# Optimization experiments

Hardware: AMD Instinct MI355X
Metric: run time of the kernel (lower is better)

## Reference

```python
"""Hybrid bidirectional encoder trunk (DEPTH layers), applied to two request groups with shared weights.

Each layer = [parallel token-mixer sub-layer] then [conv-gated-MLP sub-layer], both post-norm DeepNorm
residuals x <- LN(alpha*x + (1+gate_c)*f(adaLN_c(x))).
Token-mixer sub-layer: one combined input projection whose columns feed
  A) bidirectional multi-scale retention (chunkwise recurrent, separate learned decays per direction)
  B) multi-head latent attention (low-rank q and kv compression, decoupled shared rotary key)
  plus two per-channel sigmoid merge gates; each branch projected to D_MODEL, gated sum, one output projection.
Inputs:  x_prompt (BATCH, SEQ, D_MODEL), x_sample (DEC_BATCH, DEC_SEQ, D_MODEL),
         c_prompt (BATCH, D_MODEL), c_sample (DEC_BATCH, D_MODEL), stacked per-layer weights (DEPTH, ...).
Outputs: (y_prompt (BATCH, SEQ, D_MODEL), y_sample (DEC_BATCH, DEC_SEQ, D_MODEL)).
"""
import jax, jax.numpy as jnp
from jax import lax

D_MODEL = 1024
BATCH = 16
SEQ = 2048
DEPTH = 4
DEC_BATCH = 8
DEC_SEQ = 2048

RET_HEADS = 4
RET_QK_DIM = 128
RET_V_DIM = 256
RET_QK_W = RET_HEADS * RET_QK_DIM
RET_V_W = RET_HEADS * RET_V_DIM
RET_CHUNK = 128
MLA_HEADS = 8
MLA_NOPE = 128
MLA_ROPE = 64
MLA_V = 128
Q_LORA = 256
KV_LORA = 128
MLA_QK = MLA_NOPE + MLA_ROPE
MLA_V_W = MLA_HEADS * MLA_V
Q_BLOCK = 128
IN_SPLITS = (RET_QK_W, RET_QK_W, RET_V_W, RET_V_W, Q_LORA, KV_LORA, MLA_ROPE, D_MODEL, D_MODEL)
IN_WIDTH = sum(IN_SPLITS)
D_FF = 2816
CONV_W = 3
ROPE_THETA = 10000.0
LN_EPS = 1e-5
RMS_EPS = 1e-6
DEEPNORM_ALPHA = (2.0 * DEPTH) ** 0.25
DEEPNORM_BETA = (8.0 * DEPTH) ** -0.25


def _layernorm(x):
    xf = x.astype(jnp.float32)
    mu = jnp.mean(xf, axis=-1, keepdims=True)
    xc = xf - mu
    var = jnp.mean(xc * xc, axis=-1, keepdims=True)
    return (xc * lax.rsqrt(var + LN_EPS)).astype(x.dtype)


def _rmsnorm(x, g):
    xf = x.astype(jnp.float32)
    y = xf * lax.rsqrt(jnp.mean(xf * xf, axis=-1, keepdims=True) + RMS_EPS)
    return y.astype(x.dtype) * g


def _rope_tables(seq, dim):
    inv = 1.0 / (ROPE_THETA ** (jnp.arange(0, dim, 2, dtype=jnp.float32) / dim))
    ang = jnp.arange(seq, dtype=jnp.float32)[:, None] * inv[None, :]
    return jnp.cos(ang), jnp.sin(ang)


def _apply_rope(x, cos, sin):
    extra = x.ndim - 3
    c = cos.reshape(cos.shape[0], *([1] * extra), cos.shape[-1])
    s = sin.reshape(sin.shape[0], *([1] * extra), sin.shape[-1])
    xf = x.astype(jnp.float32)
    x1, x2 = jnp.split(xf, 2, axis=-1)
    return jnp.concatenate([x1 * c - x2 * s, x2 * c + x1 * s], axis=-1).astype(x.dtype)


def _retention_one_direction(q, k, v, log_gamma, strict):
    B, S, H, DK = q.shape
    DV = v.shape[-1]
    C = RET_CHUNK
    N = S // C
    qc = q.reshape(B, N, C, H, DK)
    kc = k.reshape(B, N, C, H, DK)
    vc = v.reshape(B, N, C, H, DV)
    idx = jnp.arange(C, dtype=jnp.float32)
    diff = idx[:, None] - idx[None, :]
    keep = (diff > 0) if strict else (diff >= 0)
    decay = jnp.where(keep[None], jnp.exp(log_gamma[:, None, None] * jnp.maximum(diff, 0.0)[None]), 0.0)
    scores = jnp.einsum('bnqhd,bnkhd->bnhqk', qc, kc) * decay[None, None]
    intra = jnp.einsum('bnhqk,bnkhe->bnqhe', scores, vc)
    q_decay = jnp.exp(log_gamma[None, :] * (idx[:, None] + 1.0))
    k_decay = jnp.exp(log_gamma[None, :] * (C - 1.0 - idx)[:, None])
    chunk_decay = jnp.exp(log_gamma * C)
    kv_chunk = jnp.einsum('bnchd,bnche->nbhde', kc * k_decay[None, None, :, :, None], vc)

    def step(state, kv_n):
        return chunk_decay[None, :, None, None] * state + kv_n, state

    _, states = lax.scan(step, jnp.zeros((B, H, DK, DV), jnp.float32), kv_chunk)
    cross = jnp.einsum('bnchd,nbhde->bnche', qc * q_decay[None, None, :, :, None], states)
    return (intra + cross).reshape(B, S, H, DV)


def _bidirectional_retention(q, k, v, decay_fwd, decay_bwd):
    dt = v.dtype
    qf, kf, vf = q.astype(jnp.float32), k.astype(jnp.float32), v.astype(jnp.float32)
    lg_f = jnp.log(jax.nn.sigmoid(decay_fwd.astype(jnp.float32)))
    lg_b = jnp.log(jax.nn.sigmoid(decay_bwd.astype(jnp.float32)))
    o_f = _retention_one_direction(qf, kf, vf, lg_f, False)
    o_b = jnp.flip(_retention_one_direction(jnp.flip(qf, 1), jnp.flip(kf, 1), jnp.flip(vf, 1), lg_b, True), 1)
    return (o_f + o_b).astype(dt)


def _mla_attention(q_nope, q_rope, k_nope, k_rope, v):
    B, S, H, _ = q_nope.shape
    NB = S // Q_BLOCK
    scale = MLA_QK ** -0.5

    def blockify(t):
        return jnp.moveaxis(t.reshape(B, NB, Q_BLOCK, *t.shape[2:]), 1, 0)

    def one_block(args):
        qn, qr = args
        s = jnp.einsum('bqhd,bkhd->bhqk', qn, k_nope) + jnp.einsum('bqhr,bkr->bhqk', qr, k_rope)
        p = jax.nn.softmax(s.astype(jnp.float32) * scale, axis=-1).astype(v.dtype)
        return jnp.einsum('bhqk,bkhe->bqhe', p, v)

    out = lax.map(one_block, (blockify(q_nope), blockify(q_rope)))
    return jnp.moveaxis(out, 0, 1).reshape(B, S, H * MLA_V)


def _dwconv3(a, w, b):
    ap = jnp.pad(a, ((0, 0), (1, 1), (0, 0)))
    return ap[:, :-2] * w[0] + ap[:, 1:-1] * w[1] + ap[:, 2:] * w[2] + b


def _encoder_layer(x, c, w_ada, b_ada, w_in, ret_decay_fwd, ret_decay_bwd, ret_gn_g, w_ret_o,
                   q_norm_g, kv_norm_g, w_uq, w_uk, w_uv, w_mla_o, w_out, ln1_g, ln1_b,
                   w_up, conv_w, conv_b, w_down, ln2_g, ln2_b):
    B, S, D = x.shape
    ada = jax.nn.silu(c) @ w_ada + b_ada
    sh1, sc1, g1, sh2, sc2, g2 = jnp.split(ada[:, None, :], 6, axis=-1)
    cos_r, sin_r = _rope_tables(S, RET_QK_DIM)
    cos_m, sin_m = _rope_tables(S, MLA_ROPE)

    h = _layernorm(x) * (1.0 + sc1) + sh1
    proj = h @ w_in
    offs, acc = [], 0
    for w in IN_SPLITS[:-1]:
        acc += w
        offs.append(acc)
    rq, rk, rv, rg, dq, dkv, kr, gA, gB = jnp.split(proj, offs, axis=-1)

    rq = _apply_rope(rq.reshape(B, S, RET_HEADS, RET_QK_DIM), cos_r, sin_r)
    rk = _apply_rope(rk.reshape(B, S, RET_HEADS, RET_QK_DIM), cos_r, sin_r) * (RET_QK_DIM ** -0.5)
    rv = rv.reshape(B, S, RET_HEADS, RET_V_DIM)
    ro = _bidirectional_retention(rq, rk, rv, ret_decay_fwd, ret_decay_bwd)
    ro = _layernorm(ro).reshape(B, S, RET_V_W) * ret_gn_g
    y_a = (jax.nn.silu(rg) * ro) @ w_ret_o

    cq = _rmsnorm(dq, q_norm_g)
    qm = (cq @ w_uq).reshape(B, S, MLA_HEADS, MLA_QK)
    q_nope, q_rope = qm[..., :MLA_NOPE], _apply_rope(qm[..., MLA_NOPE:], cos_m, sin_m)
    ckv = _rmsnorm(dkv, kv_norm_g)
    k_nope = (ckv @ w_uk).reshape(B, S, MLA_HEADS, MLA_NOPE)
    v_m = (ckv @ w_uv).reshape(B, S, MLA_HEADS, MLA_V)
    k_rope = _apply_rope(kr, cos_m, sin_m)
    y_b = _mla_attention(q_nope, q_rope, k_nope, k_rope, v_m) @ w_mla_o

    merged = jax.nn.sigmoid(gA) * y_a + jax.nn.sigmoid(gB) * y_b
    f = merged @ w_out
    x = _layernorm(DEEPNORM_ALPHA * x + (1.0 + g1) * f) * ln1_g + ln1_b

    h = _layernorm(x) * (1.0 + sc2) + sh2
    a, bgate = jnp.split(h @ w_up, 2, axis=-1)
    a = _dwconv3(a, conv_w, conv_b)
    y = (jax.nn.gelu(a, approximate=False) * bgate) @ w_down
    x = _layernorm(DEEPNORM_ALPHA * x + (1.0 + g2) * y) * ln2_g + ln2_b
    return x


def setup_inputs(seed: int = 0) -> dict:
    key = jax.random.key(seed)
    ks = jax.random.split(key, 32)
    nrm = lambda k, shp, s: jax.random.normal(k, shp, jnp.float32) * s
    L, D = DEPTH, D_MODEL
    base_decay = jnp.log(2.0 ** (5.0 + jnp.arange(RET_HEADS, dtype=jnp.float32)) - 1.0)
    return {
        "x_prompt": nrm(ks[0], (BATCH, SEQ, D), 1.0),
        "x_sample": nrm(ks[1], (DEC_BATCH, DEC_SEQ, D), 1.0),
        "c_prompt": nrm(ks[2], (BATCH, D), 1.0),
        "c_sample": nrm(ks[3], (DEC_BATCH, D), 1.0),
        "w_ada": nrm(ks[4], (L, D, 6 * D), 0.1 * D ** -0.5),
        "b_ada": nrm(ks[5], (L, 6 * D), 0.01),
        "w_in": nrm(ks[6], (L, D, IN_WIDTH), D ** -0.5),
        "ret_decay_fwd": base_decay[None] + nrm(ks[7], (L, RET_HEADS), 0.01),
        "ret_decay_bwd": base_decay[None] + nrm(ks[8], (L, RET_HEADS), 0.01),
        "ret_gn_g": 1.0 + nrm(ks[9], (L, RET_V_W), 0.01),
        "w_ret_o": nrm(ks[10], (L, RET_V_W, D), RET_V_W ** -0.5),
        "q_norm_g": 1.0 + nrm(ks[11], (L, Q_LORA), 0.01),
        "kv_norm_g": 1.0 + nrm(ks[12], (L, KV_LORA), 0.01),
        "w_uq": nrm(ks[13], (L, Q_LORA, MLA_HEADS * MLA_QK), Q_LORA ** -0.5),
        "w_uk": nrm(ks[14], (L, KV_LORA, MLA_HEADS * MLA_NOPE), KV_LORA ** -0.5),
        "w_uv": nrm(ks[15], (L, KV_LORA, MLA_V_W), KV_LORA ** -0.5),
        "w_mla_o": nrm(ks[16], (L, MLA_V_W, D), MLA_V_W ** -0.5),
        "w_out": nrm(ks[17], (L, D, D), DEEPNORM_BETA * D ** -0.5),
        "ln1_g": 1.0 + nrm(ks[18], (L, D), 0.01),
        "ln1_b": nrm(ks[19], (L, D), 0.01),
        "w_up": nrm(ks[20], (L, D, 2 * D_FF), D ** -0.5),
        "conv_w": nrm(ks[21], (L, CONV_W, D_FF), CONV_W ** -0.5),
        "conv_b": nrm(ks[22], (L, D_FF), 0.01),
        "w_down": nrm(ks[23], (L, D_FF, D), DEEPNORM_BETA * D_FF ** -0.5),
        "ln2_g": 1.0 + nrm(ks[24], (L, D), 0.01),
        "ln2_b": nrm(ks[25], (L, D), 0.01),
    }


def reference(x_prompt, x_sample, c_prompt, c_sample, w_ada, b_ada, w_in, ret_decay_fwd, ret_decay_bwd,
              ret_gn_g, w_ret_o, q_norm_g, kv_norm_g, w_uq, w_uk, w_uv, w_mla_o, w_out, ln1_g, ln1_b,
              w_up, conv_w, conv_b, w_down, ln2_g, ln2_b):
    params = (w_ada, b_ada, w_in, ret_decay_fwd, ret_decay_bwd, ret_gn_g, w_ret_o, q_norm_g, kv_norm_g,
              w_uq, w_uk, w_uv, w_mla_o, w_out, ln1_g, ln1_b, w_up, conv_w, conv_b, w_down, ln2_g, ln2_b)
    y_prompt, y_sample = x_prompt, x_sample
    for l in range(DEPTH):
        layer_params = [p[l] for p in params]
        y_prompt = _encoder_layer(y_prompt, c_prompt, *layer_params)
        y_sample = _encoder_layer(y_sample, c_sample, *layer_params)
    return (y_prompt, y_sample)
```

## Files before the change

### kernel.hip

```cpp
#include <hip/hip_runtime.h>
#include <hip/hip_cooperative_groups.h>
#include <cstdio>
#include <cstdint>
namespace cg = cooperative_groups;
namespace pg8 {
#define PG8_LAS __attribute__((address_space(3)))
typedef unsigned short bf16_t;
typedef short bf16x8 __attribute__((ext_vector_type(8)));
typedef float f32x4 __attribute__((ext_vector_type(4)));
typedef unsigned u32x4 __attribute__((ext_vector_type(4)));
constexpr int BM = 256, BK = 64, HALF = 128, HTB = HALF * BK * 2  , STAGE_BYTES = 8 * HTB, NXCD = 8, WGM = 8;

__host__ __device__ __forceinline__ int lds_byte(int r, int c) { const int st = (r >> 4) * 2 + (c >> 5), rr = r & 15, cc = c & 31, ob = rr * 64 + cc * 2; return st * 1024 + (ob ^ (((ob >> 9) & 1) << 5)); }
__host__ __device__ __forceinline__ void stage_rc(int b, int& R, int& C) { const int st = b / 1024, sb = b % 1024, swz = sb ^ (((sb >> 9) & 1) << 5); R = (st >> 1) * 16 + swz / 64; C = (st & 1) * 32 + (swz % 64) / 2; }
__host__ __device__ __forceinline__ int perm32(int rho) { const int n = rho >> 4, i = rho & 15; return 8 * (i >> 2) + 4 * n + (i & 3); }

struct Unit { int pm, pn; };
struct Gemm { const bf16_t* A; const bf16_t* Bt; int M, N, K; };

struct StaticOrder {
    int nM, nN, nwg, G, c;
    __host__ __device__ void init(int M, int N, int G_, int c_) { nM = M / BM; nN = N / BM; nwg = nM * nN; G = G_; c = c_; }
    __host__ __device__ bool next(int i, Unit& u) const {
        const long L = (long)i * G + c; if (L >= nwg) return false;
        int wgid = (int)L; { const int q = nwg / NXCD, r = nwg % NXCD, xcd = wgid % NXCD, off = wgid / NXCD; wgid = (xcd < r ? xcd * (q + 1) : r * (q + 1) + (xcd - r) * q) + off; }
        const int nig = WGM * nN, gid = wgid / nig, fm = gid * WGM, gsz = (nM - fm) < WGM ? (nM - fm) : WGM;
        u.pm = fm + ((wgid % nig) % gsz); u.pn = (wgid % nig) / gsz; return true;
    }
    __device__ __forceinline__ void a_ready(const Unit&) const {}
    __device__ __forceinline__ void done(const Unit&) const {}
};

__device__ __forceinline__ unsigned cvt_pk_bf16(float lo, float hi) { unsigned r; asm volatile("v_cvt_pk_bf16_f32 %0, %1, %2" : "=v"(r) : "v"(lo), "v"(hi)); return r; }
typedef float f32x2 __attribute__((ext_vector_type(2)));
__device__ __forceinline__ f32x2 gelu_pk(f32x2 v) {
    const f32x2 av = __builtin_elementwise_abs(v), d = av * 0.2316418882f + 1.0f;
    f32x2 t; t.x = __builtin_amdgcn_rcpf(d.x); t.y = __builtin_amdgcn_rcpf(d.y);
    f32x2 q = t * 0.5307027145f + (-0.7265760135f); q = q * t + 0.7107068705f; q = q * t + (-0.142248368f); q = q * t + 0.127414796f; q = q * t;
    const f32x2 s = (v * v) * (-0.72134752044f);
    f32x2 e; e.x = __builtin_amdgcn_exp2f(s.x); e.y = __builtin_amdgcn_exp2f(s.y);
    const f32x2 m = v * (q * e), r = v - m;
    f32x2 o; o.x = v.x < 0.f ? m.x : r.x; o.y = v.y < 0.f ? m.y : r.y; return o;
}

template <class Epi, class Sched, bool ALIGN_EPI = false, bool SP2 = false>
__device__ __forceinline__ void gemm_phase(PG8_LAS unsigned char* lds, const Gemm g, const Sched& S, const Epi& E) {
    int tid = threadIdx.x; asm volatile("" : "+v"(tid)); const int wid = __builtin_amdgcn_readfirstlane(tid >> 6), lane = tid & 63, wr = wid >> 2, wc = wid & 3, fr = lane & 15, fq = lane >> 4;
    const int K = g.K, nt = K / BK;
    unsigned voffA[2], voffB[2];
#pragma unroll
    for (int i = 0; i < 2; ++i) { int R, C; stage_rc(tid * 16 + i * 8192, R, C); const int Rb = Epi::PERM ? ((R & ~31) + perm32(R & 31)) : R;
        voffA[i] = (unsigned)(R * K + C) * 2u; voffB[i] = (unsigned)(Rb * K + C) * 2u; }
    const size_t kstep = (size_t)(BK * 2);
    const size_t hstep = (size_t)HALF * K * 2;
    const size_t tstep = 2 * hstep;
    const unsigned ldsw = (unsigned)wid * 1024u;
    const int aoff = lds_byte(wr * 64 + fr, fq * 8), boff = lds_byte(wc * 32 + fr, fq * 8);
#define PG8_SA(b, h) (((b) * 2 + (h)) * HTB)
#define PG8_SB(b, h) ((4 + (b) * 2 + (h)) * HTB)
#define PG8_STAGE(bufoff, gbase, voff) do { _Pragma("unroll") for (int _i = 0; _i < 2; ++_i) \
        __builtin_amdgcn_global_load_lds((const unsigned*)((const char*)(gbase) + (voff)[_i]), (PG8_LAS unsigned*)(lds + (bufoff) + ldsw + _i * 8192), 16, 0, 0); } while (0)
#define PG8_LDA(dst, b, h) do { _Pragma("unroll") for (int m = 0; m < 4; ++m) _Pragma("unroll") for (int k = 0; k < 2; ++k) dst[m][k] = *(const PG8_LAS bf16x8*)(lds + PG8_SA(b, h) + aoff + m * 2048 + k * 1024); } while (0)
#define PG8_LDB(dst, b, h) do { _Pragma("unroll") for (int n = 0; n < 2; ++n) _Pragma("unroll") for (int k = 0; k < 2; ++k) dst[n][k] = *(const PG8_LAS bf16x8*)(lds + PG8_SB(b, h) + boff + n * 2048 + k * 1024); } while (0)
#define PG8_MMA(ai, bj, At, Bt) do { __builtin_amdgcn_s_setprio(1); _Pragma("unroll") for (int m = 0; m < 4; ++m) _Pragma("unroll") for (int n = 0; n < 2; ++n) _Pragma("unroll") for (int k = 0; k < 2; ++k) \
        acc[ai][bj][m][n] = __builtin_amdgcn_mfma_f32_16x16x32_bf16(Bt[n][k], At[m][k], acc[ai][bj][m][n], 0, 0, 0); __builtin_amdgcn_s_setprio(0); } while (0)
#define PG8_WAIT_V(n) asm volatile("s_waitcnt vmcnt(" #n ")" ::: "memory")
#define PG8_WAIT_L(n) asm volatile("s_waitcnt lgkmcnt(" #n ")" ::: "memory")
#define PG8_BAR __builtin_amdgcn_s_barrier()
#define PG8_SCHED __builtin_amdgcn_sched_barrier(0)
    Unit cur, nxt; int ui = 0;
    if (!S.next(0, cur)) return;
    f32x4 acc[2][2][4][2];
#pragma unroll
    for (int a = 0; a < 2; ++a)
#pragma unroll
        for (int b = 0; b < 2; ++b)
#pragma unroll
            for (int m = 0; m < 4; ++m)
#pragma unroll
                for (int n = 0; n < 2; ++n) acc[a][b][m][n] = (f32x4){0.f, 0.f, 0.f, 0.f};
    bf16x8 At[4][2], B0[2][2], B1[2][2];
    const char* cA = (const char*)g.A + (size_t)cur.pm * tstep; const char* cB = (const char*)g.Bt + (size_t)cur.pn * tstep;
    S.a_ready(cur);
    if constexpr (SP2) {
        PG8_STAGE(PG8_SB(0, 0), cB, voffB); PG8_STAGE(PG8_SB(0, 1), cB + hstep, voffB); PG8_STAGE(PG8_SA(0, 0), cA, voffA); PG8_STAGE(PG8_SA(0, 1), cA + hstep, voffA);
        if (wr == 1) PG8_BAR;
        PG8_WAIT_V(2); PG8_BAR;
        PG8_STAGE(PG8_SB(1, 0), cB + kstep, voffB); PG8_STAGE(PG8_SA(1, 0), cA + kstep, voffA); PG8_STAGE(PG8_SB(1, 1), cB + hstep + kstep, voffB);
        PG8_WAIT_V(6); PG8_BAR;
    } else {
        PG8_STAGE(PG8_SB(0, 0), cB, voffB); PG8_STAGE(PG8_SA(0, 0), cA, voffA); PG8_STAGE(PG8_SB(0, 1), cB + hstep, voffB); PG8_STAGE(PG8_SA(0, 1), cA + hstep, voffA);
        if (wr == 1) PG8_BAR;
        PG8_WAIT_V(4); PG8_BAR;
        PG8_STAGE(PG8_SB(1, 0), cB + kstep, voffB); PG8_STAGE(PG8_SA(1, 0), cA + kstep, voffA); PG8_STAGE(PG8_SB(1, 1), cB + hstep + kstep, voffB);
        PG8_WAIT_V(6); PG8_BAR;
    }
    for (;;) {
        const bool has_next = S.next(ui + 1, nxt);
        const char* nA = has_next ? (const char*)g.A + (size_t)nxt.pm * tstep : cA; const char* nB = has_next ? (const char*)g.Bt + (size_t)nxt.pn * tstep : cB;
        for (int t = 0; t < nt; t += 2) {
            const bool last = (t == nt - 2);
            const char* a1 = cA + (size_t)(t + 1) * kstep;
            const char* a2 = last ? nA : cA + (size_t)(t + 2) * kstep; const char* b2 = last ? nB : cB + (size_t)(t + 2) * kstep;
            const char* a3 = a2 + kstep; const char* b3 = b2 + kstep;
            if (last && has_next) S.a_ready(nxt);
            if constexpr (SP2) {
            PG8_LDB(B0, 0, 0); PG8_LDB(B1, 0, 1); PG8_SCHED; PG8_LDA(At, 0, 0); PG8_STAGE(PG8_SA(1, 1), a1 + hstep, voffA);
            PG8_WAIT_V(8); PG8_WAIT_L(0); PG8_BAR; PG8_MMA(0, 0, At, B0); PG8_MMA(0, 1, At, B1); PG8_BAR; PG8_SCHED;
            PG8_LDA(At, 0, 1); PG8_STAGE(PG8_SB(0, 0), b2, voffB); PG8_STAGE(PG8_SB(0, 1), b2 + hstep, voffB); PG8_STAGE(PG8_SA(0, 0), a2, voffA);
            PG8_WAIT_V(8); PG8_WAIT_L(0); PG8_BAR; PG8_MMA(1, 0, At, B0); PG8_MMA(1, 1, At, B1); PG8_BAR; PG8_SCHED;
            PG8_LDB(B0, 1, 0); PG8_LDB(B1, 1, 1); PG8_SCHED; PG8_LDA(At, 1, 0); PG8_STAGE(PG8_SA(0, 1), a2 + hstep, voffA);
            PG8_WAIT_V(8); PG8_WAIT_L(0); PG8_BAR; PG8_MMA(0, 0, At, B0); PG8_MMA(0, 1, At, B1); PG8_BAR; PG8_SCHED;
            PG8_LDA(At, 1, 1); PG8_STAGE(PG8_SB(1, 0), b3, voffB); PG8_STAGE(PG8_SB(1, 1), b3 + hstep, voffB); PG8_STAGE(PG8_SA(1, 0), a3, voffA);
            PG8_WAIT_V(8); PG8_WAIT_L(0); PG8_BAR; PG8_MMA(1, 0, At, B0); PG8_MMA(1, 1, At, B1); PG8_BAR; PG8_SCHED;
            } else {
            PG8_LDB(B0, 0, 0); PG8_SCHED; PG8_LDA(At, 0, 0); PG8_STAGE(PG8_SA(1, 1), a1 + hstep, voffA);
            PG8_WAIT_L(8); PG8_BAR; PG8_WAIT_L(0); PG8_MMA(0, 0, At, B0); PG8_BAR; PG8_SCHED;
            PG8_LDB(B1, 0, 1); PG8_STAGE(PG8_SB(0, 0), b2, voffB);
            PG8_BAR; PG8_WAIT_L(0); PG8_MMA(0, 1, At, B1); PG8_BAR;
            PG8_LDA(At, 0, 1); PG8_STAGE(PG8_SA(0, 0), a2, voffA);
            PG8_BAR; PG8_WAIT_L(0); PG8_MMA(1, 0, At, B0); PG8_BAR; PG8_SCHED;
            PG8_STAGE(PG8_SB(0, 1), b2 + hstep, voffB);
            PG8_WAIT_V(6); PG8_BAR; PG8_MMA(1, 1, At, B1); PG8_BAR;
            PG8_LDB(B0, 1, 0); PG8_SCHED; PG8_LDA(At, 1, 0); PG8_STAGE(PG8_SA(0, 1), a2 + hstep, voffA);
            PG8_WAIT_L(8); PG8_BAR; PG8_WAIT_L(0); PG8_MMA(0, 0, At, B0); PG8_BAR; PG8_SCHED;
            PG8_LDB(B1, 1, 1); PG8_STAGE(PG8_SB(1, 0), b3, voffB);
            PG8_BAR; PG8_WAIT_L(0); PG8_MMA(0, 1, At, B1); PG8_BAR;
            PG8_LDA(At, 1, 1); PG8_STAGE(PG8_SA(1, 0), a3, voffA);
            PG8_BAR; PG8_WAIT_L(0); PG8_MMA(1, 0, At, B0); PG8_BAR; PG8_SCHED;
            PG8_STAGE(PG8_SB(1, 1), b3 + hstep, voffB);
            PG8_WAIT_V(6); PG8_BAR; PG8_MMA(1, 1, At, B1); PG8_BAR;
            }
        }
        if constexpr (ALIGN_EPI) { if (wr == 0) PG8_BAR; }
        if constexpr (!Epi::AFTER_DRAIN) { E(acc, cur, wr, wc, fr, fq); S.done(cur); }
        if (!has_next) break;
#pragma unroll
        for (int a = 0; a < 2; ++a)
#pragma unroll
            for (int b = 0; b < 2; ++b)
#pragma unroll
                for (int m = 0; m < 4; ++m)
#pragma unroll
                    for (int n = 0; n < 2; ++n) acc[a][b][m][n] = (f32x4){0.f, 0.f, 0.f, 0.f};
        cur = nxt; cA = nA; cB = nB; ++ui;
        if constexpr (ALIGN_EPI) { if (wr == 1) PG8_BAR; }
    }
    PG8_WAIT_V(0);
    if constexpr (!ALIGN_EPI) { if (wr == 0) PG8_BAR; }
    PG8_BAR;
    if constexpr (Epi::AFTER_DRAIN) { E.fused(acc, cur, wr, wc, fr, fq, lds, wid, lane); S.done(cur); }
#undef PG8_SA
#undef PG8_SB
#undef PG8_STAGE
#undef PG8_LDA
#undef PG8_LDB
#undef PG8_MMA
#undef PG8_WAIT_V
#undef PG8_WAIT_L
#undef PG8_BAR
#undef PG8_SCHED
}
}
namespace mk {
using pg8::bf16_t; using pg8::f32x4; using pg8::u32x4; using pg8::Unit; using pg8::f32x2;
typedef short bf16x8 __attribute__((ext_vector_type(8)));
typedef short s16x4 __attribute__((ext_vector_type(4)));
typedef float f32x16 __attribute__((ext_vector_type(16)));
#define LAS __attribute__((address_space(3)))

constexpr int DM = 1024, SEQ = 2048, NBATCH = 24, DEPTH = 4;
constexpr int GSEQ = 8, T = GSEQ * SEQ, NG = NBATCH / GSEQ;
constexpr int NIN = 5632, NUP = 5632, DFF = 2816;
constexpr float LN_EPS = 1e-5f, RMS_EPS = 1e-6f;
constexpr float ALPHA = 1.681792830507429f;
constexpr float QSCALE = 0.07216878364870322f * 1.4426950408889634f;
constexpr float RKSCALE = 0.08838834764831845f;
enum { I_XP = 0, I_XS, I_CP, I_CS, I_WADA, I_BADA, I_WIN, I_RDF, I_RDB, I_GN, I_WRETO, I_QNG, I_KVNG, I_WUQ, I_WUK, I_WUV, I_WMLAO, I_WOUT,
       I_LN1G, I_LN1B, I_WUP, I_CONVW, I_CONVB, I_WDOWN, I_LN2G, I_LN2B, N_INPUTS };
constexpr size_t MiB = 1u << 20;
constexpr size_t WS_ADA = 1 * MiB, WS_COSR = 4 * MiB, WS_SINR = 4 * MiB + 512 * 1024, WS_COSM = 5 * MiB, WS_SINM = 5 * MiB + 256 * 1024;
constexpr size_t WS_SSQQ = 5 * MiB + 512 * 1024, WS_SSQKV = 5 * MiB + 768 * 1024;
constexpr size_t WS_W = 6 * MiB;
constexpr size_t WO_IN = 0, WO_RETO = WO_IN + (size_t)NIN * 1024 * 2, WO_UQ = WO_RETO + 1024 * 1024 * 2, WO_UKV = WO_UQ + 1536 * 256 * 2,
                 WO_MLAO = WO_UKV + 2048 * 128 * 2, WO_OUT = WO_MLAO + 1024 * 1024 * 2, WO_UP = WO_OUT + 1024 * 1024 * 2, WO_DOWN = WO_UP + (size_t)NUP * 1024 * 2,
                 W_LAYER = WO_DOWN + (size_t)1024 * DFF * 2;
static_assert(W_LAYER * 4 <= 139 * MiB, "weights");
constexpr size_t WS_H = 145 * MiB, WS_QR = 177 * MiB, WS_KR = 193 * MiB, WS_VR = 209 * MiB, WS_GR = 241 * MiB, WS_DQ = 273 * MiB, WS_DKV = 281 * MiB, WS_KROPE = 285 * MiB,
                 WS_GA = 288 * MiB, WS_GB = 320 * MiB, WS_QN = 352 * MiB, WS_QRP = 384 * MiB, WS_KN = 400 * MiB, WS_VM = 432 * MiB, WS_RO = 464 * MiB, WS_END = 496 * MiB;
constexpr size_t WS_AO = WS_QN, WS_MG = WS_VR, WS_AB = 177 * MiB, WS_U = 353 * MiB;
static_assert(WS_AB + (size_t)T * NUP * 2 <= WS_U && WS_U + (size_t)T * DFF * 2 <= WS_END, "ffn overlay");
constexpr int LDS_BYTES = 147456;

__device__ __forceinline__ unsigned cvtpk(float lo, float hi) { unsigned r; asm volatile("v_cvt_pk_bf16_f32 %0, %1, %2" : "=v"(r) : "v"(lo), "v"(hi)); return r; }
__device__ __forceinline__ float bf2f(unsigned short b) { return __uint_as_float((unsigned)b << 16); }
__device__ __forceinline__ float bflo(unsigned w) { return __uint_as_float(w << 16); }
__device__ __forceinline__ float bfhi(unsigned w) { return __uint_as_float(w & 0xffff0000u); }
__device__ __forceinline__ float sigmoidf_(float x) { return 1.0f / (1.0f + __expf(-x)); }
__device__ __forceinline__ u32x4 pack8(const f32x4 a, const f32x4 b) { u32x4 w; w.x = cvtpk(a[0], a[1]); w.y = cvtpk(a[2], a[3]); w.z = cvtpk(b[0], b[1]); w.w = cvtpk(b[2], b[3]); return w; }
__device__ __forceinline__ void unpack8(const u32x4 w, f32x4& a, f32x4& b) { a = (f32x4){bflo(w.x), bfhi(w.x), bflo(w.y), bfhi(w.y)}; b = (f32x4){bflo(w.z), bfhi(w.z), bflo(w.w), bfhi(w.w)}; }
__device__ __forceinline__ float wave_sum(float v) {
#pragma unroll
    for (int o = 1; o < 64; o <<= 1) v += __shfl_xor(v, o);
    return v;
}
__device__ __forceinline__ void rope8(f32x4& v0, f32x4& v1, const f32x4 c, const f32x4 s) {
    float a, b;
    a = v0[0]; b = v0[1]; v0[0] = a * c[0] - b * s[0]; v0[1] = b * c[0] + a * s[0];
    a = v0[2]; b = v0[3]; v0[2] = a * c[1] - b * s[1]; v0[3] = b * c[1] + a * s[1];
    a = v1[0]; b = v1[1]; v1[0] = a * c[2] - b * s[2]; v1[1] = b * c[2] + a * s[2];
    a = v1[2]; b = v1[3]; v1[2] = a * c[3] - b * s[3]; v1[3] = b * c[3] + a * s[3];
}

struct EpiCommon { static constexpr bool PERM = true, AFTER_DRAIN = false; };

struct EpiIn : EpiCommon {
    unsigned char* ws;
    __device__ __forceinline__ void operator()(const f32x4 (&acc)[2][2][4][2], const Unit& u, int wr, int wc, int fr, int fq) const {
        const int pn = u.pn, cw = wc * 32 + 8 * fq;
        const float* cosR = (const float*)(ws + WS_COSR); const float* sinR = (const float*)(ws + WS_SINR);
        const float* cosM = (const float*)(ws + WS_COSM); const float* sinM = (const float*)(ws + WS_SINM);
#pragma unroll
        for (int ai = 0; ai < 2; ++ai)
#pragma unroll
            for (int m = 0; m < 4; ++m) {
                const int r = u.pm * 256 + ai * 128 + wr * 64 + m * 16 + fr, pos = r & (SEQ - 1);
                if (pn < 4) {
                    bf16_t* dst = (bf16_t*)(ws + (pn < 2 ? WS_QR : WS_KR)) + (size_t)r * 512 + (pn & 1) * 256 + cw;
                    const float sc = pn < 2 ? 1.0f : RKSCALE;
                    const f32x4 c = *(const f32x4*)(cosR + pos * 64 + (cw >> 1)), s = *(const f32x4*)(sinR + pos * 64 + (cw >> 1));
#pragma unroll
                    for (int bj = 0; bj < 2; ++bj) { f32x4 v0 = acc[ai][bj][m][0], v1 = acc[ai][bj][m][1]; rope8(v0, v1, c, s); v0 = v0 * sc; v1 = v1 * sc; *(u32x4*)(dst + bj * 128) = pack8(v0, v1); }
                } else if (pn < 8) {
                    bf16_t* dst = (bf16_t*)(ws + WS_VR) + (size_t)r * 1024 + (pn - 4) * 256 + cw;
#pragma unroll
                    for (int bj = 0; bj < 2; ++bj) *(u32x4*)(dst + bj * 128) = pack8(acc[ai][bj][m][0], acc[ai][bj][m][1]);
                } else if (pn < 12) {
                    bf16_t* dst = (bf16_t*)(ws + WS_GR) + (size_t)r * 1024 + (pn - 8) * 256 + cw;
#pragma unroll
                    for (int bj = 0; bj < 2; ++bj) { f32x4 v0 = acc[ai][bj][m][0], v1 = acc[ai][bj][m][1];
#pragma unroll
                        for (int e = 0; e < 4; ++e) { v0[e] = v0[e] * sigmoidf_(v0[e]); v1[e] = v1[e] * sigmoidf_(v1[e]); }
                        *(u32x4*)(dst + bj * 128) = pack8(v0, v1); }
                } else if (pn == 12) {
                    bf16_t* dst = (bf16_t*)(ws + WS_DQ) + (size_t)r * 256 + cw; float ss = 0.f;
#pragma unroll
                    for (int bj = 0; bj < 2; ++bj) { const f32x4 v0 = acc[ai][bj][m][0], v1 = acc[ai][bj][m][1];
                        ss += (v0[0] * v0[0] + v0[1] * v0[1]) + (v0[2] * v0[2] + v0[3] * v0[3]) + (v1[0] * v1[0] + v1[1] * v1[1]) + (v1[2] * v1[2] + v1[3] * v1[3]);
                        *(u32x4*)(dst + bj * 128) = pack8(v0, v1); }
                    ss += __shfl_xor(ss, 16); ss += __shfl_xor(ss, 32);
                    if (fq == 0) ((float*)(ws + WS_SSQQ))[(size_t)r * 4 + wc] = ss;
                } else if (pn == 13) {
                    { const f32x4 v0 = acc[ai][0][m][0], v1 = acc[ai][0][m][1];
                      float ss = (v0[0] * v0[0] + v0[1] * v0[1]) + (v0[2] * v0[2] + v0[3] * v0[3]) + (v1[0] * v1[0] + v1[1] * v1[1]) + (v1[2] * v1[2] + v1[3] * v1[3]);
                      *(u32x4*)((bf16_t*)(ws + WS_DKV) + (size_t)r * 128 + cw) = pack8(v0, v1);
                      ss += __shfl_xor(ss, 16); ss += __shfl_xor(ss, 32);
                      if (fq == 0) ((float*)(ws + WS_SSQKV))[(size_t)r * 4 + wc] = ss; }
                    if (wc < 2) { f32x4 v0 = acc[ai][1][m][0], v1 = acc[ai][1][m][1];
                      const f32x4 c = *(const f32x4*)(cosM + pos * 32 + (cw >> 1)), s = *(const f32x4*)(sinM + pos * 32 + (cw >> 1));
                      rope8(v0, v1, c, s); *(u32x4*)((bf16_t*)(ws + WS_KROPE) + (size_t)r * 64 + cw) = pack8(v0, v1); }
                } else {
                    bf16_t* dst = (bf16_t*)(ws + (pn < 18 ? WS_GA : WS_GB)) + (size_t)r * 1024 + ((pn - 14) & 3) * 256 + cw;
#pragma unroll
                    for (int bj = 0; bj < 2; ++bj) { f32x4 v0 = acc[ai][bj][m][0], v1 = acc[ai][bj][m][1];
#pragma unroll
                        for (int e = 0; e < 4; ++e) { v0[e] = sigmoidf_(v0[e]); v1[e] = sigmoidf_(v1[e]); }
                        *(u32x4*)(dst + bj * 128) = pack8(v0, v1); }
                }
                asm volatile("" ::: "memory");
            }
    }
};
struct EpiUQ : EpiCommon {
    unsigned char* ws;
    __device__ __forceinline__ void operator()(const f32x4 (&acc)[2][2][4][2], const Unit& u, int wr, int wc, int fr, int fq) const {
        const int pn = u.pn, cw = wc * 32 + 8 * fq;
        const float* cosM = (const float*)(ws + WS_COSM); const float* sinM = (const float*)(ws + WS_SINM);
#pragma unroll
        for (int ai = 0; ai < 2; ++ai)
#pragma unroll
            for (int m = 0; m < 4; ++m) {
                const int r = u.pm * 256 + ai * 128 + wr * 64 + m * 16 + fr, pos = r & (SEQ - 1);
                const f32x4 q4 = *(const f32x4*)((const float*)(ws + WS_SSQQ) + (size_t)r * 4);
                const float rs = rsqrtf(((q4[0] + q4[1]) + (q4[2] + q4[3])) * (1.0f / 256.0f) + RMS_EPS) * QSCALE;
                if (pn < 4) {
                    bf16_t* dst = (bf16_t*)(ws + WS_QN) + (size_t)r * 1024 + pn * 256 + cw;
#pragma unroll
                    for (int bj = 0; bj < 2; ++bj) *(u32x4*)(dst + bj * 128) = pack8(acc[ai][bj][m][0] * rs, acc[ai][bj][m][1] * rs);
                } else {
                    bf16_t* dst = (bf16_t*)(ws + WS_QRP) + (size_t)r * 512 + (pn - 4) * 256 + cw;
                    const int i0 = ((wc & 1) * 32 + 8 * fq) >> 1;
                    const f32x4 c = *(const f32x4*)(cosM + pos * 32 + i0), s = *(const f32x4*)(sinM + pos * 32 + i0);
#pragma unroll
                    for (int bj = 0; bj < 2; ++bj) { f32x4 v0 = acc[ai][bj][m][0], v1 = acc[ai][bj][m][1]; rope8(v0, v1, c, s); *(u32x4*)(dst + bj * 128) = pack8(v0 * rs, v1 * rs); }
                }
                asm volatile("" ::: "memory");
            }
    }
};
struct EpiUKV : EpiCommon {
    unsigned char* ws;
    __device__ __forceinline__ void operator()(const f32x4 (&acc)[2][2][4][2], const Unit& u, int wr, int wc, int fr, int fq) const {
        const int pn = u.pn, cw = wc * 32 + 8 * fq;
#pragma unroll
        for (int ai = 0; ai < 2; ++ai)
#pragma unroll
            for (int m = 0; m < 4; ++m) {
                const int r = u.pm * 256 + ai * 128 + wr * 64 + m * 16 + fr;
                const f32x4 q4 = *(const f32x4*)((const float*)(ws + WS_SSQKV) + (size_t)r * 4);
                const float rs = rsqrtf(((q4[0] + q4[1]) + (q4[2] + q4[3])) * (1.0f / 128.0f) + RMS_EPS);
                bf16_t* dst = (bf16_t*)(ws + (pn < 4 ? WS_KN : WS_VM)) + (size_t)r * 1024 + (pn & 3) * 256 + cw;
#pragma unroll
                for (int bj = 0; bj < 2; ++bj) *(u32x4*)(dst + bj * 128) = pack8(acc[ai][bj][m][0] * rs, acc[ai][bj][m][1] * rs);
                asm volatile("" ::: "memory");
            }
    }
};
template <bool FIRST> struct EpiMerge : EpiCommon {
    unsigned char* ws;
    __device__ __forceinline__ void operator()(const f32x4 (&acc)[2][2][4][2], const Unit& u, int wr, int wc, int fr, int fq) const {
        const int cw = u.pn * 256 + wc * 32 + 8 * fq;
#pragma unroll
        for (int ai = 0; ai < 2; ++ai)
#pragma unroll
            for (int m = 0; m < 4; ++m) {
                const size_t off = (size_t)(u.pm * 256 + ai * 128 + wr * 64 + m * 16 + fr) * 1024 + cw;
#pragma unroll
                for (int bj = 0; bj < 2; ++bj) {
                    f32x4 g0, g1; unpack8(*(const u32x4*)((const bf16_t*)(ws + (FIRST ? WS_GA : WS_GB)) + off + bj * 128), g0, g1);
                    f32x4 v0 = acc[ai][bj][m][0] * g0, v1 = acc[ai][bj][m][1] * g1;
                    bf16_t* dst = (bf16_t*)(ws + WS_MG) + off + bj * 128;
                    if (!FIRST) { f32x4 p0, p1; unpack8(*(const u32x4*)dst, p0, p1); v0 += p0; v1 += p1; }
                    *(u32x4*)dst = pack8(v0, v1);
                }
                asm volatile("" ::: "memory");
            }
    }
};
struct EpiRes : EpiCommon {
    float* x; const float* gate;
    __device__ __forceinline__ void operator()(const f32x4 (&acc)[2][2][4][2], const Unit& u, int wr, int wc, int fr, int fq) const {
        const int cw = u.pn * 256 + wc * 32 + 8 * fq;
        const float* gp = gate + (size_t)(u.pm >> 3) * 6144 + cw;
        f32x4 gg[2][2];
#pragma unroll
        for (int bj = 0; bj < 2; ++bj)
#pragma unroll
            for (int n = 0; n < 2; ++n) gg[bj][n] = *(const f32x4*)(gp + bj * 128 + 4 * n) + 1.0f;
#pragma unroll
        for (int ai = 0; ai < 2; ++ai)
#pragma unroll
            for (int m = 0; m < 4; ++m) {
                float* xp = x + (size_t)(u.pm * 256 + ai * 128 + wr * 64 + m * 16 + fr) * 1024 + cw;
#pragma unroll
                for (int bj = 0; bj < 2; ++bj)
#pragma unroll
                    for (int n = 0; n < 2; ++n) { f32x4* q = (f32x4*)(xp + bj * 128 + 4 * n); *q = *q * ALPHA + gg[bj][n] * acc[ai][bj][m][n]; }
                asm volatile("" ::: "memory");
            }
    }
};
struct EpiUp : EpiCommon {
    unsigned char* ws;
    __device__ __forceinline__ void operator()(const f32x4 (&acc)[2][2][4][2], const Unit& u, int wr, int wc, int fr, int fq) const {
        const int cw = u.pn * 256 + wc * 32 + 8 * fq;
#pragma unroll
        for (int ai = 0; ai < 2; ++ai)
#pragma unroll
            for (int m = 0; m < 4; ++m) {
                bf16_t* dst = (bf16_t*)(ws + WS_AB) + (size_t)(u.pm * 256 + ai * 128 + wr * 64 + m * 16 + fr) * NUP + cw;
#pragma unroll
                for (int bj = 0; bj < 2; ++bj) *(u32x4*)(dst + bj * 128) = pack8(acc[ai][bj][m][0], acc[ai][bj][m][1]);
            }
    }
};
#define SBAR() __builtin_amdgcn_sched_barrier(0)
__device__ __forceinline__ int crow(int r, int hi) { return (r & 3) + 8 * (r >> 2) + 4 * hi; }
__device__ __forceinline__ int v_st(int k, int c) { const int kk = (k & ~0xC) | ((k & 4) << 1) | ((k & 8) >> 1); return ((kk >> 3) * 4 + (c >> 5)) * 512 + ((kk & 7) * 32 + (c & 31)) * 2; }
__device__ __forceinline__ int v_rd_base(int lane) { return ((lane & 3) << 3) | (((lane >> 2) & 3) << 6) | (((lane >> 4) & 1) << 5) | (((lane >> 5) & 1) << 8); }
constexpr int v_rd_off(int d0, int ks, int half) { return d0 * 512 + ks * 4096 + half * 2048; }
template <int OFF> __device__ __forceinline__ s16x4 tr_read(int vb) {
    s16x4 r; asm volatile("ds_read_b64_tr_b16 %0, %1 offset:%2" : "=&v"(r) : "v"(vb), "i"(OFF) : "memory"); return r;
}
template <int D0> __device__ __forceinline__ void pv_one(f32x16& od, int vb, bf16x8 pa0, bf16x8 pa1, bf16x8 pa2, bf16x8 pa3) {
    const s16x4 l0 = tr_read<v_rd_off(D0, 0, 0)>(vb), h0 = tr_read<v_rd_off(D0, 0, 1)>(vb), l1 = tr_read<v_rd_off(D0, 1, 0)>(vb), h1 = tr_read<v_rd_off(D0, 1, 1)>(vb);
    const s16x4 l2 = tr_read<v_rd_off(D0, 2, 0)>(vb), h2 = tr_read<v_rd_off(D0, 2, 1)>(vb), l3 = tr_read<v_rd_off(D0, 3, 0)>(vb), h3 = tr_read<v_rd_off(D0, 3, 1)>(vb);
    asm volatile("s_waitcnt lgkmcnt(0)" ::: "memory"); SBAR();
#define PK(L, H) (bf16x8){L[0], L[1], L[2], L[3], H[0], H[1], H[2], H[3]}
    od = __builtin_amdgcn_mfma_f32_32x32x16_bf16(pa0, PK(l0, h0), od, 0, 0, 0);
    od = __builtin_amdgcn_mfma_f32_32x32x16_bf16(pa1, PK(l1, h1), od, 0, 0, 0);
    od = __builtin_amdgcn_mfma_f32_32x32x16_bf16(pa2, PK(l2, h2), od, 0, 0, 0);
    od = __builtin_amdgcn_mfma_f32_32x32x16_bf16(pa3, PK(l3, h3), od, 0, 0, 0);
#undef PK
}
__device__ __forceinline__ void pv_d0(f32x16* o, int vb, bf16x8 pa0, bf16x8 pa1, bf16x8 pa2, bf16x8 pa3) {
    pv_one<0>(o[0], vb, pa0, pa1, pa2, pa3); pv_one<1>(o[1], vb, pa0, pa1, pa2, pa3); pv_one<2>(o[2], vb, pa0, pa1, pa2, pa3); pv_one<3>(o[3], vb, pa0, pa1, pa2, pa3);
}
__device__ __forceinline__ void pack_p(const f32x16& p0, const f32x16& p1, bf16x8& pa0, bf16x8& pa1, bf16x8& pa2, bf16x8& pa3) {
#define PK4(P, BASE, OUT) do { unsigned a0 = cvtpk(P[BASE + 0], P[BASE + 1]), a1 = cvtpk(P[BASE + 2], P[BASE + 3]);   \
    unsigned b0 = cvtpk(P[BASE + 4], P[BASE + 5]), b1 = cvtpk(P[BASE + 6], P[BASE + 7]);                              \
    auto r0 = __builtin_amdgcn_permlane32_swap(a0, b0, false, false); auto r1 = __builtin_amdgcn_permlane32_swap(a1, b1, false, false); \
    u32x4 w = {r0[0], r1[0], r0[1], r1[1]}; OUT = *reinterpret_cast<bf16x8*>(&w); } while (0)
    PK4(p0, 0, pa0); PK4(p0, 8, pa1); PK4(p1, 0, pa2); PK4(p1, 8, pa3);
#undef PK4
}
constexpr float FA_THR = 11.5f;
__device__ __forceinline__ void partialSM(f32x16& p0, f32x16& p1, float& m_reg, float& alpha) {
    float pmax = p0[0];
#pragma unroll
    for (int r = 1; r < 16; ++r) pmax = fmaxf(pmax, p0[r]);
#pragma unroll
    for (int r = 0; r < 16; ++r) pmax = fmaxf(pmax, p1[r]);
    { auto rr = __builtin_amdgcn_permlane32_swap(__float_as_uint(pmax), __float_as_uint(pmax), false, false);
      pmax = fmaxf(__uint_as_float(rr[0]), __uint_as_float(rr[1])); }
    float mn;
    if (__builtin_expect(__all(pmax - m_reg <= FA_THR), 1)) { mn = m_reg; alpha = 1.f; }
    else { mn = fmaxf(m_reg, pmax); alpha = __builtin_amdgcn_exp2f(m_reg - mn); m_reg = mn; }
#pragma unroll
    for (int r = 0; r < 16; ++r) p0[r] = p0[r] - mn;
#pragma unroll
    for (int r = 0; r < 16; ++r) p1[r] = p1[r] - mn;
#pragma unroll
    for (int r = 0; r < 16; ++r) p0[r] = __builtin_amdgcn_exp2f(p0[r]);
}
__device__ __forceinline__ void finishSM(f32x16& p0, f32x16& p1, float alpha, float& l_reg, bf16x8& pa0, bf16x8& pa1, bf16x8& pa2, bf16x8& pa3) {
#pragma unroll
    for (int r = 0; r < 16; ++r) p1[r] = __builtin_amdgcn_exp2f(p1[r]);
    float ps = 0;
#pragma unroll
    for (int r = 0; r < 16; ++r) ps += p0[r];
#pragma unroll
    for (int r = 0; r < 16; ++r) ps += p1[r];
    { auto rr = __builtin_amdgcn_permlane32_swap(__float_as_uint(ps), __float_as_uint(ps), false, false);
      ps = __uint_as_float(rr[0]) + __uint_as_float(rr[1]); }
    l_reg = l_reg * alpha + ps;
    pack_p(p0, p1, pa0, pa1, pa2, pa3);
}
template <int HALF> __device__ __forceinline__ void decay_half(f32x16& p, float dbase, float lf2, float nlb2) {
#pragma unroll
    for (int r = 0; r < 16; ++r) { const float d = dbase - (float)((r & 3) + 8 * (r >> 2) + 32 * HALF); const float e = d * (d >= 0.f ? lf2 : nlb2); p[r] *= __builtin_amdgcn_exp2f(e); }
}

struct FaArgs {
    const bf16_t* Q1; const bf16_t* Q2; const bf16_t* K1; const bf16_t* K2; const bf16_t* V; bf16_t* O;
    int q0; float lf2, nlb2;
};
template <int MODE> __device__ __forceinline__ void flash_unit(const FaArgs& A, char* lds) {
    constexpr int ND0 = MODE == 0 ? 12 : 8, KROW = ND0 * 32, SHM_V = 64 * 256, SHM_K = 64 * KROW, SDEPTH = 1, NLD = MODE == 0 ? 5 : 4;
    constexpr int LDQ1 = MODE == 0 ? 1024 : 512, LDQ2 = 512, LDK1 = MODE == 0 ? 1024 : 512, LDK2 = 64, LDV = 1024, LDO = 1024;
    int tid = threadIdx.x; asm volatile("" : "+v"(tid)); const int wid = tid >> 6, lane = tid & 63, r32 = lane & 31, hi = lane >> 5;
    char* V_lds = lds; char* K_lds = lds + 2 * SHM_V;
    float* wsf = (float*)(lds + 2 * SHM_V + 2 * SHM_K) + wid * 64; float* li_l = wsf; float* al_l = wsf + 32;
#define KSWZ(row, colB) ((row) * KROW + ((colB) ^ (((row) & 7) << 4)))
    float m_reg = -1e30f, l_reg = 0.f; f32x16 o[4] = {}; bf16x8 qr[8];
    char* qs = lds + 2 * SHM_V + 2 * SHM_K + 2048 + tid * 16;
    {
        const long qrow = A.q0 + wid * 32 + r32;
        const bf16_t* Qw = A.Q1 + qrow * LDQ1 + hi * 8;
#pragma unroll
        for (int d0 = 0; d0 < 8; ++d0) qr[d0] = *reinterpret_cast<const bf16x8*>(Qw + d0 * 16);
        if constexpr (MODE == 0) {
            const bf16_t* Qw2 = A.Q2 + qrow * LDQ2 + hi * 8;
#pragma unroll
            for (int d0 = 0; d0 < 4; ++d0) *reinterpret_cast<bf16x8*>(qs + d0 * 8192) = *reinterpret_cast<const bf16x8*>(Qw2 + d0 * 16);
        }
    }
    const int sr = tid >> 4, sc = (tid & 15) * 8, vst0 = v_st(sr, sc), vst1 = v_st(32 + sr, sc);
    const int sr2 = tid >> 3, sc2 = (tid & 7) * 8;
    const int vb0 = (int)(uintptr_t)V_lds + v_rd_base(lane);
    struct { bf16x8 vs0, vs1, ks0, ks1, kr; } st_[SDEPTH];
#define SLOAD(i, k0) do { st_[i].vs0 = *(const bf16x8*)(A.V + (long)((k0) + sr) * LDV + sc); st_[i].vs1 = *(const bf16x8*)(A.V + (long)((k0) + 32 + sr) * LDV + sc); \
    st_[i].ks0 = *(const bf16x8*)(A.K1 + (long)((k0) + sr) * LDK1 + sc); st_[i].ks1 = *(const bf16x8*)(A.K1 + (long)((k0) + 32 + sr) * LDK1 + sc); \
    if constexpr (MODE == 0) st_[i].kr = *(const bf16x8*)(A.K2 + (long)((k0) + sr2) * LDK2 + sc2); } while (0)
#define SWRITE(b, i) do { *(bf16x8*)(V_lds + (b) * SHM_V + vst0) = st_[i].vs0; *(bf16x8*)(V_lds + (b) * SHM_V + vst1) = st_[i].vs1; \
    *(bf16x8*)(K_lds + (b) * SHM_K + KSWZ(sr, sc * 2)) = st_[i].ks0; *(bf16x8*)(K_lds + (b) * SHM_K + KSWZ(32 + sr, sc * 2)) = st_[i].ks1; \
    if constexpr (MODE == 0) *(bf16x8*)(K_lds + (b) * SHM_K + KSWZ(sr2, 256 + sc2 * 2)) = st_[i].kr; } while (0)
#define SWAIT() do { if constexpr (SDEPTH == 2) { if constexpr (NLD == 5) asm volatile("s_waitcnt vmcnt(5)" ::: "memory"); else asm volatile("s_waitcnt vmcnt(4)" ::: "memory"); } \
    else asm volatile("s_waitcnt vmcnt(0)" ::: "memory"); } while (0)
#define RESC(a) do { if constexpr (MODE == 0) { if (__any((a) < 1.f)) { if (hi == 0) al_l[r32] = (a); asm volatile("s_waitcnt lgkmcnt(0)" ::: "memory"); \
    _Pragma("unroll") for (int d = 0; d < 4; ++d) _Pragma("unroll") for (int r = 0; r < 16; ++r) o[d][r] *= al_l[crow(r, hi)]; } } } while (0)
#define QKT(P0, P1, KB) do { P0 = f32x16{}; P1 = f32x16{}; \
    _Pragma("unroll") for (int d0 = 0; d0 < 8; ++d0) { const int cb = (d0 * 16 + hi * 8) * 2; \
      const bf16x8 b0 = *reinterpret_cast<const bf16x8*>((KB) + KSWZ(r32, cb)); const bf16x8 b1 = *reinterpret_cast<const bf16x8*>((KB) + KSWZ(32 + r32, cb)); \
      P0 = __builtin_amdgcn_mfma_f32_32x32x16_bf16(b0, qr[d0], P0, 0, 0, 0); P1 = __builtin_amdgcn_mfma_f32_32x32x16_bf16(b1, qr[d0], P1, 0, 0, 0); } \
    if constexpr (MODE == 0) { _Pragma("unroll") for (int d0 = 0; d0 < 4; ++d0) { const int cb = ((8 + d0) * 16 + hi * 8) * 2; const bf16x8 qx = *reinterpret_cast<const bf16x8*>(qs + d0 * 8192); \
      const bf16x8 b0 = *reinterpret_cast<const bf16x8*>((KB) + KSWZ(r32, cb)); const bf16x8 b1 = *reinterpret_cast<const bf16x8*>((KB) + KSWZ(32 + r32, cb)); \
      P0 = __builtin_amdgcn_mfma_f32_32x32x16_bf16(b0, qx, P0, 0, 0, 0); P1 = __builtin_amdgcn_mfma_f32_32x32x16_bf16(b1, qx, P1, 0, 0, 0); } } } while (0)
    const float tq = (float)(A.q0 + wid * 32 + r32 - 4 * hi);
#define PARTIAL(P0, P1, AL, J) do { if constexpr (MODE == 0) partialSM(P0, P1, m_reg, AL); else decay_half<0>(P0, tq - (float)((J) * 64), A.lf2, A.nlb2); } while (0)
#define FINISH(P0, P1, AL, J) do { if constexpr (MODE == 0) finishSM(P0, P1, AL, l_reg, pa0, pa1, pa2, pa3); else { decay_half<1>(P1, tq - (float)((J) * 64), A.lf2, A.nlb2); pack_p(P0, P1, pa0, pa1, pa2, pa3); } } while (0)
    f32x16 pA0, pA1, pB0, pB1; float alA = 1.f, alB = 1.f; bf16x8 pa0, pa1, pa2, pa3; constexpr int NT = SEQ / 64;
    constexpr int SE = 0, SO = SDEPTH - 1;
    SLOAD(SE, 0); asm volatile("s_waitcnt vmcnt(0)" ::: "memory"); SWRITE(0, SE); __syncthreads();
    QKT(pA0, pA1, K_lds); PARTIAL(pA0, pA1, alA, 0);
    SLOAD(SO, 64); if constexpr (SDEPTH == 2) { SLOAD(SE, 128); }
    SWAIT(); SWRITE(1, SO); __syncthreads();
    for (int j = 1; j + 1 < NT; j += 2) {
        SBAR(); QKT(pB0, pB1, K_lds + SHM_K);
        FINISH(pA0, pA1, alA, j - 1); SBAR();
        SLOAD(SO, (j + SDEPTH) * 64); SBAR();
        pv_d0(o, vb0, pa0, pa1, pa2, pa3); PARTIAL(pB0, pB1, alB, j);
        __syncthreads(); SWAIT(); SWRITE(0, SE);
        RESC(alB); __syncthreads();
        SBAR(); QKT(pA0, pA1, K_lds);
        FINISH(pB0, pB1, alB, j); SBAR();
        if (SDEPTH == 1 || j + 3 < NT) SLOAD(SE, (j + 1 + SDEPTH) * 64); SBAR();
        pv_d0(o, vb0 + SHM_V, pa0, pa1, pa2, pa3); PARTIAL(pA0, pA1, alA, j + 1);
        __syncthreads(); SWAIT(); SWRITE(1, SO);
        RESC(alA); __syncthreads();
    }
    SBAR(); QKT(pB0, pB1, K_lds + SHM_K);
    FINISH(pA0, pA1, alA, NT - 2); SBAR();
    pv_d0(o, vb0, pa0, pa1, pa2, pa3); PARTIAL(pB0, pB1, alB, NT - 1);
    __syncthreads(); RESC(alB);
    FINISH(pB0, pB1, alB, NT - 1); SBAR();
    pv_d0(o, vb0 + SHM_V, pa0, pa1, pa2, pa3);
    float rli[16];
    if constexpr (MODE == 0) {
        if (hi == 0) li_l[r32] = l_reg; asm volatile("s_waitcnt lgkmcnt(0)" ::: "memory");
#pragma unroll
        for (int r = 0; r < 16; ++r) rli[r] = __builtin_amdgcn_rcpf(li_l[crow(r, hi)]);
    } else {
#pragma unroll
        for (int r = 0; r < 16; ++r) rli[r] = 1.f;
    }
    bf16_t* Ow = A.O + (long)(A.q0 + wid * 32) * LDO;
#pragma unroll
    for (int r = 0; r < 16; ++r) { const int orow = crow(r, hi);
#pragma unroll
        for (int d0 = 0; d0 < 4; ++d0) { const float v = o[d0][r] * rli[r]; Ow[(long)orow * LDO + d0 * 32 + r32] = (bf16_t)(cvtpk(v, v) & 0xffffu); } }
    __syncthreads();
#undef KSWZ
#undef SLOAD
#undef SWRITE
#undef SWAIT
#undef RESC
#undef QKT
#undef PARTIAL
#undef FINISH
}
__device__ __forceinline__ int map_col(int id, int n) {
    if (id == 0) {
        if (n < 1024) { const int j = n & 127; return (n & ~127) + (j & 1) * 64 + (j >> 1); }
        if (n < 3456) return n;
        if (n < 3520) { const int j = n - 3456; return 3456 + (j & 1) * 32 + (j >> 1); }
        if (n < 3584) return -1;
        return n - 64;
    }
    if (id == 2) {
        if (n < 1024) return (n >> 7) * 192 + (n & 127);
        const int j = n - 1024, h = j >> 6, jj = j & 63; return h * 192 + 128 + (jj & 1) * 32 + (jj >> 1);
    }
    return n;
}
__device__ __forceinline__ void transpose_item(const float* W, int K, int Nsrc, bf16_t* WT, int row_off, int nblk, int mapid, const float* rowscale, LAS float* scr, int item, int lane) {
    const int kb = item / nblk, nb = item % nblk, k0 = 64 * kb, n0 = 32 * nb;
    const int sc = map_col(mapid, n0 + (lane & 31));
#pragma unroll 8
    for (int i = 0; i < 32; ++i) { const int kk = 2 * i + (lane >> 5); float v = sc >= 0 ? W[(size_t)(k0 + kk) * Nsrc + sc] : 0.f; if (rowscale) v *= rowscale[k0 + kk]; scr[kk * 33 + (lane & 31)] = v; }
    asm volatile("s_waitcnt lgkmcnt(0)" ::: "memory");
    const int c = lane & 7;
#pragma unroll
    for (int j = 0; j < 4; ++j) { const int n = (lane >> 3) + 8 * j; const LAS float* s = scr + (8 * c) * 33 + n;
        u32x4 o; o.x = cvtpk(s[0 * 33], s[1 * 33]); o.y = cvtpk(s[2 * 33], s[3 * 33]); o.z = cvtpk(s[4 * 33], s[5 * 33]); o.w = cvtpk(s[6 * 33], s[7 * 33]);
        *(u32x4*)(WT + (size_t)(row_off + n0 + n) * K + k0 + 8 * c) = o; }
    asm volatile("s_waitcnt lgkmcnt(0)" ::: "memory");
}
struct KP { const float* in[N_INPUTS]; float* out; unsigned char* ws; int lo, hi; };

__device__ __forceinline__ void prologue(const KP& p, unsigned char* lds) {
    int tid = threadIdx.x; asm volatile("" : "+v"(tid)); int Gd = gridDim.x, cb_ = blockIdx.x; asm volatile("" : "+s"(Gd), "+s"(cb_)); const int lane = tid & 63, wave = tid >> 6, G = Gd;
    float* sl = (float*)lds;
    float* red = (float*)(lds + 98304);
    for (int u = cb_; u < DEPTH * 48; u += G) {
        const int l = u / 48, cb = u % 48;
        for (int i = tid; i < NBATCH * DM; i += 512) { const int b = i >> 10, k = i & 1023; const float c = b < 16 ? p.in[I_CP][b * DM + k] : p.in[I_CS][(b - 16) * DM + k]; sl[i] = c * sigmoidf_(c); }
        __syncthreads();
        const int col = cb * 128 + (tid & 127), kq = tid >> 7;
        const float* W = p.in[I_WADA] + (size_t)l * DM * 6144 + (size_t)(kq * 256) * 6144 + col;
        float acc[NBATCH];
#pragma unroll
        for (int b = 0; b < NBATCH; ++b) acc[b] = 0.f;
        for (int k = 0; k < 256; ++k) { const float w = W[(size_t)k * 6144];
#pragma unroll
            for (int b = 0; b < NBATCH; ++b) acc[b] = fmaf(sl[b * DM + kq * 256 + k], w, acc[b]); }
        if (kq > 0) {
#pragma unroll
            for (int b = 0; b < NBATCH; ++b) red[((kq - 1) * NBATCH + b) * 128 + (tid & 127)] = acc[b];
        }
        __syncthreads();
        if (kq == 0) { float* ada = (float*)(p.ws + WS_ADA) + (size_t)l * NBATCH * 6144; const float bias = p.in[I_BADA][l * 6144 + col];
#pragma unroll
            for (int b = 0; b < NBATCH; ++b) ada[(size_t)b * 6144 + col] = acc[b] + red[(0 * NBATCH + b) * 128 + tid] + red[(1 * NBATCH + b) * 128 + tid] + red[(2 * NBATCH + b) * 128 + tid] + bias; }
        __syncthreads();
    }
    { float* cosR = (float*)(p.ws + WS_COSR); float* sinR = (float*)(p.ws + WS_SINR); float* cosM = (float*)(p.ws + WS_COSM); float* sinM = (float*)(p.ws + WS_SINM);
      for (int i = cb_ * 512 + tid; i < SEQ * 96; i += G * 512) {
          const int pos = i / 96, j = i % 96; const bool isr = j < 64; const int idx = isr ? j : j - 64;
          const float inv = isr ? exp2f(-13.287712379549449f * (float)idx * (1.0f / 64.0f)) : exp2f(-13.287712379549449f * (float)idx * (1.0f / 32.0f));
          const float ang = (float)pos * inv;
          const double tr = (double)ang * 0.15915494309189535; const double fr = tr - floor(tr);
          const float a2 = (float)(fr * 6.283185307179586);
          const float cs = cosf(a2), sn = sinf(a2);
          if (isr) { cosR[pos * 64 + idx] = cs; sinR[pos * 64 + idx] = sn; } else { cosM[pos * 32 + idx] = cs; sinM[pos * 32 + idx] = sn; }
      } }
    LAS float* scr = (LAS float*)((LAS unsigned char*)lds + wave * 16384);
    constexpr int IT_IN = 16 * 176, IT_SQ = 16 * 32, IT_UQ = 4 * 48, IT_UK = 2 * 32, IT_UP = 16 * 176, IT_DN = 44 * 32;
    constexpr int IT_LAYER = IT_IN + 3 * IT_SQ + IT_UQ + 2 * IT_UK + IT_UP + IT_DN;
    const int gw = cb_ * 8 + wave, NGW = G * 8;
    for (int it = gw; it < DEPTH * IT_LAYER; it += NGW) {
        const int l = it / IT_LAYER; int r = it % IT_LAYER; unsigned char* wl = p.ws + WS_W + (size_t)l * W_LAYER;
        if (r < IT_IN) { transpose_item(p.in[I_WIN] + (size_t)l * 1024 * 5568, 1024, 5568, (bf16_t*)(wl + WO_IN), 0, 176, 0, nullptr, scr, r, lane); continue; } r -= IT_IN;
        if (r < IT_SQ) { transpose_item(p.in[I_WRETO] + (size_t)l * 1024 * 1024, 1024, 1024, (bf16_t*)(wl + WO_RETO), 0, 32, 1, nullptr, scr, r, lane); continue; } r -= IT_SQ;
        if (r < IT_UQ) { transpose_item(p.in[I_WUQ] + (size_t)l * 256 * 1536, 256, 1536, (bf16_t*)(wl + WO_UQ), 0, 48, 2, p.in[I_QNG] + l * 256, scr, r, lane); continue; } r -= IT_UQ;
        if (r < IT_UK) { transpose_item(p.in[I_WUK] + (size_t)l * 128 * 1024, 128, 1024, (bf16_t*)(wl + WO_UKV), 0, 32, 1, p.in[I_KVNG] + l * 128, scr, r, lane); continue; } r -= IT_UK;
        if (r < IT_UK) { transpose_item(p.in[I_WUV] + (size_t)l * 128 * 1024, 128, 1024, (bf16_t*)(wl + WO_UKV), 1024, 32, 1, p.in[I_KVNG] + l * 128, scr, r, lane); continue; } r -= IT_UK;
        if (r < IT_SQ) { transpose_item(p.in[I_WMLAO] + (size_t)l * 1024 * 1024, 1024, 1024, (bf16_t*)(wl + WO_MLAO), 0, 32, 1, nullptr, scr, r, lane); continue; } r -= IT_SQ;
        if (r < IT_SQ) { transpose_item(p.in[I_WOUT] + (size_t)l * 1024 * 1024, 1024, 1024, (bf16_t*)(wl + WO_OUT), 0, 32, 1, nullptr, scr, r, lane); continue; } r -= IT_SQ;
        if (r < IT_UP) { transpose_item(p.in[I_WUP] + (size_t)l * 1024 * 5632, 1024, 5632, (bf16_t*)(wl + WO_UP), 0, 176, 1, nullptr, scr, r, lane); continue; } r -= IT_UP;
        transpose_item(p.in[I_WDOWN] + (size_t)l * 2816 * 1024, 2816, 1024, (bf16_t*)(wl + WO_DOWN), 0, 32, 1, nullptr, scr, r, lane);
    }
}

template <int MODE> __device__ __forceinline__ void row_phase(const KP& p, int g, const float* lng, const float* lnb, const float* mod  ) {
    int tid = threadIdx.x; asm volatile("" : "+v"(tid)); int Gd = gridDim.x, cb_ = blockIdx.x; asm volatile("" : "+s"(Gd), "+s"(cb_)); const int lane = tid & 63, gw = cb_ * 8 + (tid >> 6), NGW = Gd * 8;
    bf16_t* H = (bf16_t*)(p.ws + WS_H);
    for (int r = gw; r < T; r += NGW) {
        const int gr = g * T + r, b = gr >> 11;
        float* xrow = p.out + (size_t)gr * DM;
        const float* src = MODE == 0 ? (gr < 16 * SEQ ? p.in[I_XP] + (size_t)gr * DM : p.in[I_XS] + (size_t)(gr - 16 * SEQ) * DM) : xrow;
        f32x4 v[4];
#pragma unroll
        for (int j = 0; j < 4; ++j) v[j] = *((const f32x4*)src + lane + 64 * j);
        if (MODE != 0) {
            float s = 0.f;
#pragma unroll
            for (int j = 0; j < 4; ++j) s += (v[j][0] + v[j][1]) + (v[j][2] + v[j][3]);
            const float mean = wave_sum(s) * (1.f / DM); float s2 = 0.f;
#pragma unroll
            for (int j = 0; j < 4; ++j) { v[j] = v[j] - mean; s2 += (v[j][0] * v[j][0] + v[j][1] * v[j][1]) + (v[j][2] * v[j][2] + v[j][3] * v[j][3]); }
            const float rstd = rsqrtf(wave_sum(s2) * (1.f / DM) + LN_EPS);
#pragma unroll
            for (int j = 0; j < 4; ++j) { const f32x4 gg = *((const f32x4*)lng + lane + 64 * j), bb = *((const f32x4*)lnb + lane + 64 * j); v[j] = v[j] * rstd * gg + bb; }
        }
#pragma unroll
        for (int j = 0; j < 4; ++j) *((f32x4*)xrow + lane + 64 * j) = v[j];
        if (mod) {
            float s = 0.f;
#pragma unroll
            for (int j = 0; j < 4; ++j) s += (v[j][0] + v[j][1]) + (v[j][2] + v[j][3]);
            const float mean = wave_sum(s) * (1.f / DM); float s2 = 0.f;
#pragma unroll
            for (int j = 0; j < 4; ++j) { v[j] = v[j] - mean; s2 += (v[j][0] * v[j][0] + v[j][1] * v[j][1]) + (v[j][2] * v[j][2] + v[j][3] * v[j][3]); }
            const float rstd = rsqrtf(wave_sum(s2) * (1.f / DM) + LN_EPS);
            const float* mb = mod + (size_t)b * 6144;
#pragma unroll
            for (int j = 0; j < 4; ++j) { const f32x4 sh = *((const f32x4*)mb + lane + 64 * j), sc = *((const f32x4*)(mb + 1024) + lane + 64 * j);
                const f32x4 h = v[j] * rstd * (sc + 1.0f) + sh;
                unsigned long long w = (unsigned long long)cvtpk(h[0], h[1]) | ((unsigned long long)cvtpk(h[2], h[3]) << 32);
                *((unsigned long long*)(H + (size_t)r * DM) + lane + 64 * j) = w; }
        }
    }
}
__device__ __forceinline__ void rogate_phase(const KP& p, const float* gn) {
    int tid = threadIdx.x; asm volatile("" : "+v"(tid)); int Gd = gridDim.x, cb_ = blockIdx.x; asm volatile("" : "+s"(Gd), "+s"(cb_)); const int lane = tid & 63, gw = cb_ * 8 + (tid >> 6), NGW = Gd * 8;
    bf16_t* RO = (bf16_t*)(p.ws + WS_RO); const bf16_t* GR = (const bf16_t*)(p.ws + WS_GR);
    const int c0 = (lane >> 4) * 256 + (lane & 15) * 8;
    for (int r = gw; r < T; r += NGW) {
        f32x4 a[4];
        unpack8(*(const u32x4*)(RO + (size_t)r * 1024 + c0), a[0], a[1]); unpack8(*(const u32x4*)(RO + (size_t)r * 1024 + c0 + 128), a[2], a[3]);
        float s = 0.f;
#pragma unroll
        for (int j = 0; j < 4; ++j) s += (a[j][0] + a[j][1]) + (a[j][2] + a[j][3]);
        s += __shfl_xor(s, 1); s += __shfl_xor(s, 2); s += __shfl_xor(s, 4); s += __shfl_xor(s, 8);
        const float mean = s * (1.f / 256.f); float s2 = 0.f;
#pragma unroll
        for (int j = 0; j < 4; ++j) { a[j] = a[j] - mean; s2 += (a[j][0] * a[j][0] + a[j][1] * a[j][1]) + (a[j][2] * a[j][2] + a[j][3] * a[j][3]); }
        s2 += __shfl_xor(s2, 1); s2 += __shfl_xor(s2, 2); s2 += __shfl_xor(s2, 4); s2 += __shfl_xor(s2, 8);
        const float rstd = rsqrtf(s2 * (1.f / 256.f) + LN_EPS);
#pragma unroll
        for (int hh = 0; hh < 2; ++hh) {
            f32x4 g0, g1; unpack8(*(const u32x4*)(GR + (size_t)r * 1024 + c0 + hh * 128), g0, g1);
            const f32x4 w0 = *(const f32x4*)(gn + c0 + hh * 128), w1 = *(const f32x4*)(gn + c0 + hh * 128 + 4);
            *(u32x4*)(RO + (size_t)r * 1024 + c0 + hh * 128) = pack8(a[2 * hh] * rstd * w0 * g0, a[2 * hh + 1] * rstd * w1 * g1);
        }
    }
}
__device__ __forceinline__ void conv_phase(const KP& p, const float* cw, const float* cb) {
    const bf16_t* AB = (const bf16_t*)(p.ws + WS_AB); bf16_t* U = (bf16_t*)(p.ws + WS_U);
    constexpr int CH = DFF / 8;
    int tid = threadIdx.x; asm volatile("" : "+v"(tid)); int Gd = gridDim.x, cb_ = blockIdx.x; asm volatile("" : "+s"(Gd), "+s"(cb_));
    for (int it = cb_ * 512 + tid; it < T * CH; it += Gd * 512) {
        const int r = it / CH, c = (it % CH) * 8, pos = r & (SEQ - 1);
        f32x4 a0, a1, t0, t1, acc0, acc1;
        { const f32x4 w0 = *(const f32x4*)(cw + DFF + c), w1 = *(const f32x4*)(cw + DFF + c + 4); unpack8(*(const u32x4*)(AB + (size_t)r * NUP + c), a0, a1);
          acc0 = a0 * w0 + *(const f32x4*)(cb + c); acc1 = a1 * w1 + *(const f32x4*)(cb + c + 4); }
        if (pos > 0) { const f32x4 w0 = *(const f32x4*)(cw + c), w1 = *(const f32x4*)(cw + c + 4); unpack8(*(const u32x4*)(AB + (size_t)(r - 1) * NUP + c), t0, t1); acc0 += t0 * w0; acc1 += t1 * w1; }
        if (pos < SEQ - 1) { const f32x4 w0 = *(const f32x4*)(cw + 2 * DFF + c), w1 = *(const f32x4*)(cw + 2 * DFF + c + 4); unpack8(*(const u32x4*)(AB + (size_t)(r + 1) * NUP + c), t0, t1); acc0 += t0 * w0; acc1 += t1 * w1; }
        unpack8(*(const u32x4*)(AB + (size_t)r * NUP + DFF + c), t0, t1);
        const f32x2 g0 = pg8::gelu_pk((f32x2){acc0[0], acc0[1]}), g1 = pg8::gelu_pk((f32x2){acc0[2], acc0[3]}), g2 = pg8::gelu_pk((f32x2){acc1[0], acc1[1]}), g3 = pg8::gelu_pk((f32x2){acc1[2], acc1[3]});
        const f32x4 o0 = (f32x4){g0.x, g0.y, g1.x, g1.y} * t0, o1 = (f32x4){g2.x, g2.y, g3.x, g3.y} * t1;
        *(u32x4*)(U + (size_t)r * DFF + c) = pack8(o0, o1);
    }
}
#ifndef MK_PHASES
#define MK_PHASES 0xFFFF
#endif
#define PH(k) if constexpr ((MK_PHASES >> (k)) & 1)
template <class Epi> __device__ __forceinline__ void run_gemm(unsigned char* lds, const bf16_t* A, const bf16_t* Bt, int N, int K, const Epi& E) {
    asm volatile("" : "+s"(K));
    pg8::Gemm g{A, Bt, T, N, K}; pg8::StaticOrder S; int Gd = gridDim.x, cb_ = blockIdx.x; asm volatile("" : "+s"(Gd), "+s"(cb_)); S.init(T, N, Gd, cb_);
    pg8::gemm_phase<Epi, pg8::StaticOrder, true, true>((PG8_LAS unsigned char*)lds, g, S, E);
}
typedef const __attribute__((address_space(4))) KP* KPC;
__global__ void __launch_bounds__(512) mega(KP p_arg) {
    extern __shared__ __attribute__((aligned(16))) unsigned char lds[];
    cg::grid_group grid = cg::this_grid();
    int s = 0; const int s_lo = p_arg.lo, s_hi = p_arg.hi;
#define STEP_BEGIN if (s >= s_lo && s < s_hi) { if (s > s_lo) grid.sync(); \
        KPC kp = (KPC)__builtin_amdgcn_kernarg_segment_ptr(); int l = l_, g = g_; asm volatile("" : "+s"(kp), "+s"(l), "+s"(g)); \
        int G = gridDim.x, cblk = blockIdx.x; asm volatile("" : "+s"(G), "+s"(cblk)); (void)G; (void)cblk; \
        KP p; _Pragma("unroll") for (int i_ = 0; i_ < N_INPUTS; ++i_) p.in[i_] = kp->in[i_]; p.out = kp->out; p.ws = kp->ws; p.lo = 0; p.hi = 0; unsigned char* ws = p.ws; \
        const unsigned char* wl = ws + WS_W + (size_t)l * W_LAYER; (void)wl; \
        const float* ada_l = (const float*)(ws + WS_ADA) + (size_t)l * NBATCH * 6144; (void)ada_l;     \
        const float* ada_g = ada_l + (size_t)(g * GSEQ) * 6144; (void)ada_g;                           \
        float* xg = p.out + (size_t)g * T * DM; (void)xg;
#define STEP_END } ++s;
    { const int l_ = 0, g_ = 0; STEP_BEGIN PH(0) prologue(p, (unsigned char*)lds); STEP_END }
    for (int g_ = 0; g_ < NG; ++g_) {
        for (int l_ = 0; l_ < DEPTH; ++l_) {
            if (l_ == 0) { STEP_BEGIN PH(11) row_phase<0>(p, g, nullptr, nullptr, ada_l); STEP_END }
            STEP_BEGIN PH(1) { EpiIn E; E.ws = ws; run_gemm(lds, (const bf16_t*)(ws + WS_H), (const bf16_t*)(wl + WO_IN), NIN, 1024, E); } STEP_END
            STEP_BEGIN {
                PH(2) for (int L = cblk; L < 512; L += G) {
                    const int x = L & 7, j = L >> 3, qb = j & 7, bh = (j >> 3) * 8 + x, b = bh >> 3, h = (bh & 7) >> 1, dvh = bh & 1;
                    const float df = p.in[I_RDF][l * 4 + h], db = p.in[I_RDB][l * 4 + h];
                    FaArgs A; const size_t rb = (size_t)b * SEQ;
                    A.Q1 = (const bf16_t*)(ws + WS_QR) + rb * 512 + h * 128; A.Q2 = nullptr;
                    A.K1 = (const bf16_t*)(ws + WS_KR) + rb * 512 + h * 128; A.K2 = nullptr;
                    A.V = (const bf16_t*)(ws + WS_VR) + rb * 1024 + h * 256 + dvh * 128;
                    A.O = (bf16_t*)(ws + WS_RO) + rb * 1024 + h * 256 + dvh * 128; A.q0 = qb * 256;
                    A.lf2 = -log1pf(expf(-df)) * 1.4426950408889634f; A.nlb2 = log1pf(expf(-db)) * 1.4426950408889634f;
                    flash_unit<1>(A, (char*)lds);
                }
                PH(12) { EpiUQ E; E.ws = ws; run_gemm(lds, (const bf16_t*)(ws + WS_DQ), (const bf16_t*)(wl + WO_UQ), 1536, 256, E); }
                PH(14) { EpiUKV E; E.ws = ws; run_gemm(lds, (const bf16_t*)(ws + WS_DKV), (const bf16_t*)(wl + WO_UKV), 2048, 128, E); }
            } STEP_END
            STEP_BEGIN {
                PH(3) for (int L = cblk; L < 512; L += G) {
                    const int x = L & 7, j = L >> 3, qb = j & 7, bh = (j >> 3) * 8 + x, b = bh >> 3, h = bh & 7;
                    FaArgs A; const size_t rb = (size_t)b * SEQ;
                    A.Q1 = (const bf16_t*)(ws + WS_QN) + rb * 1024 + h * 128; A.Q2 = (const bf16_t*)(ws + WS_QRP) + rb * 512 + h * 64;
                    A.K1 = (const bf16_t*)(ws + WS_KN) + rb * 1024 + h * 128; A.K2 = (const bf16_t*)(ws + WS_KROPE) + rb * 64;
                    A.V = (const bf16_t*)(ws + WS_VM) + rb * 1024 + h * 128;
                    A.O = (bf16_t*)(ws + WS_AO) + rb * 1024 + h * 128; A.q0 = qb * 256; A.lf2 = 0.f; A.nlb2 = 0.f;
                    flash_unit<0>(A, (char*)lds);
                }
                PH(13) rogate_phase(p, p.in[I_GN] + l * 1024);
            } STEP_END
            STEP_BEGIN {
                PH(4) { EpiMerge<true> E; E.ws = ws; run_gemm(lds, (const bf16_t*)(ws + WS_RO), (const bf16_t*)(wl + WO_RETO), 1024, 1024, E); }
                PH(4) { EpiMerge<false> E; E.ws = ws; run_gemm(lds, (const bf16_t*)(ws + WS_AO), (const bf16_t*)(wl + WO_MLAO), 1024, 1024, E); }
            } STEP_END
            STEP_BEGIN PH(5) { EpiRes E; E.x = xg; E.gate = ada_g + 2048; run_gemm(lds, (const bf16_t*)(ws + WS_MG), (const bf16_t*)(wl + WO_OUT), 1024, 1024, E); } STEP_END
            STEP_BEGIN PH(6) row_phase<1>(p, g, p.in[I_LN1G] + l * DM, p.in[I_LN1B] + l * DM, ada_l + 3072); STEP_END
            STEP_BEGIN PH(7) { EpiUp E; E.ws = ws; run_gemm(lds, (const bf16_t*)(ws + WS_H), (const bf16_t*)(wl + WO_UP), NUP, 1024, E); } STEP_END
            STEP_BEGIN PH(8) conv_phase(p, p.in[I_CONVW] + (size_t)l * 3 * DFF, p.in[I_CONVB] + (size_t)l * DFF); STEP_END
            STEP_BEGIN PH(9) { EpiRes E; E.x = xg; E.gate = ada_g + 5120; run_gemm(lds, (const bf16_t*)(ws + WS_U), (const bf16_t*)(wl + WO_DOWN), 1024, DFF, E); } STEP_END
            STEP_BEGIN PH(10) row_phase<2>(p, g, p.in[I_LN2G] + l * DM, p.in[I_LN2B] + l * DM, l + 1 < DEPTH ? ada_l + (size_t)NBATCH * 6144 : nullptr); STEP_END
        }
    }
#undef STEP_BEGIN
#undef STEP_END
}
}

extern "C" void kernel_launch(void* const* d_in, const int* in_sizes, int n_in, void* d_out, int out_size, void* d_ws, size_t ws_size, hipStream_t stream) {
    static int grid = 0;
    if (grid == 0) {
        if (n_in != mk::N_INPUTS || ws_size < mk::WS_END) { fprintf(stderr, "kernel_launch: unexpected n_in %d / ws %zu\n", n_in, ws_size); grid = -1; return; }
        int dev = 0, cus = 0, per_cu = 0;
        hipGetDevice(&dev); hipDeviceGetAttribute(&cus, hipDeviceAttributeMultiprocessorCount, dev);
        if (hipFuncSetAttribute((const void*)mk::mega, hipFuncAttributeMaxDynamicSharedMemorySize, mk::LDS_BYTES) != hipSuccess) { fprintf(stderr, "kernel_launch: hipFuncSetAttribute failed\n"); grid = -1; return; }
        if (hipOccupancyMaxActiveBlocksPerMultiprocessor(&per_cu, (const void*)mk::mega, 512, mk::LDS_BYTES) != hipSuccess || per_cu < 1) { fprintf(stderr, "kernel_launch: occupancy query says %d\n", per_cu); per_cu = 1; }
        (void)hipGetLastError();
        grid = cus * per_cu;
        fprintf(stderr, "kernel_launch: grid %d (cus %d x %d)\n", grid, cus, per_cu);
    }
    if (grid < 0) return;
    mk::KP p{};
    for (int i = 0; i < mk::N_INPUTS; ++i) p.in[i] = (const float*)d_in[i];
    p.out = (float*)d_out; p.ws = (unsigned char*)d_ws; p.lo = 0; p.hi = 1 << 30;
    void* args[] = {&p};
    hipError_t e = hipLaunchCooperativeKernel((const void*)mk::mega, dim3(grid), dim3(512), args, mk::LDS_BYTES, stream);
    if (e != hipSuccess) fprintf(stderr, "kernel_launch: cooperative launch failed: %s (grid %d)\n", hipGetErrorString(e), grid);
}
```

Before: 17.85 ms.

## Replace cooperative grid.sync with hierarchical per-XCD atomic barrier

Adds a two-level grid barrier: blocks first arrive on a per-XCD counter, then one leader per XCD arrives on a top-level counter, with generation counters and a spin timeout. This replaces cg grid.sync between phases and is meant to cut cross-die atomic traffic and barrier latency. Thread and wave ids now come from mbcnt plus a wave index held in a scalar register, and epilogue pointers are pinned into SGPRs. A memset of the first 16KB of the workspace before each launch resets the counters. The risks are correctness if the workspace head overlaps live data, and the timeout path breaking out of the barrier without synchronising.

```diff
diff --git a/kernel.hip b/kernel.hip
--- a/kernel.hip
+++ b/kernel.hip
@@ -44,8 +44,8 @@
 }
 
 template <class Epi, class Sched, bool ALIGN_EPI = false, bool SP2 = false>
-__device__ __forceinline__ void gemm_phase(PG8_LAS unsigned char* lds, const Gemm g, const Sched& S, const Epi& E) {
-    int tid = threadIdx.x; asm volatile("" : "+v"(tid)); const int wid = __builtin_amdgcn_readfirstlane(tid >> 6), lane = tid & 63, wr = wid >> 2, wc = wid & 3, fr = lane & 15, fq = lane >> 4;
+__device__ __forceinline__ void gemm_phase(PG8_LAS unsigned char* lds, const Gemm g, const Sched& S, const Epi& E, const int wv_) {
+    int tid; asm volatile("v_mbcnt_lo_u32_b32 %0, -1, 0\n\tv_mbcnt_hi_u32_b32 %0, -1, %0" : "=v"(tid)); tid += wv_ * 64; const int wid = __builtin_amdgcn_readfirstlane(tid >> 6), lane = tid & 63, wr = wid >> 2, wc = wid & 3, fr = lane & 15, fq = lane >> 4;
     const int K = g.K, nt = K / BK;
     unsigned voffA[2], voffB[2];
 #pragma unroll
@@ -218,6 +218,7 @@
     unsigned char* ws;
     __device__ __forceinline__ void operator()(const f32x4 (&acc)[2][2][4][2], const Unit& u, int wr, int wc, int fr, int fq) const {
         const int pn = u.pn, cw = wc * 32 + 8 * fq;
+        unsigned char* ws = this->ws; asm volatile("" : "+s"(ws));
         const float* cosR = (const float*)(ws + WS_COSR); const float* sinR = (const float*)(ws + WS_SINR);
         const float* cosM = (const float*)(ws + WS_COSM); const float* sinM = (const float*)(ws + WS_SINM);
 #pragma unroll
@@ -275,6 +276,7 @@
     unsigned char* ws;
     __device__ __forceinline__ void operator()(const f32x4 (&acc)[2][2][4][2], const Unit& u, int wr, int wc, int fr, int fq) const {
         const int pn = u.pn, cw = wc * 32 + 8 * fq;
+        unsigned char* ws = this->ws; asm volatile("" : "+s"(ws));
         const float* cosM = (const float*)(ws + WS_COSM); const float* sinM = (const float*)(ws + WS_SINM);
 #pragma unroll
         for (int ai = 0; ai < 2; ++ai)
@@ -302,6 +304,7 @@
     unsigned char* ws;
     __device__ __forceinline__ void operator()(const f32x4 (&acc)[2][2][4][2], const Unit& u, int wr, int wc, int fr, int fq) const {
         const int pn = u.pn, cw = wc * 32 + 8 * fq;
+        unsigned char* ws = this->ws; asm volatile("" : "+s"(ws));
 #pragma unroll
         for (int ai = 0; ai < 2; ++ai)
 #pragma unroll
@@ -320,6 +323,7 @@
     unsigned char* ws;
     __device__ __forceinline__ void operator()(const f32x4 (&acc)[2][2][4][2], const Unit& u, int wr, int wc, int fr, int fq) const {
         const int cw = u.pn * 256 + wc * 32 + 8 * fq;
+        unsigned char* ws = this->ws; asm volatile("" : "+s"(ws));
 #pragma unroll
         for (int ai = 0; ai < 2; ++ai)
 #pragma unroll
@@ -341,6 +345,7 @@
     float* x; const float* gate;
     __device__ __forceinline__ void operator()(const f32x4 (&acc)[2][2][4][2], const Unit& u, int wr, int wc, int fr, int fq) const {
         const int cw = u.pn * 256 + wc * 32 + 8 * fq;
+        float* x = this->x; const float* gate = this->gate; asm volatile("" : "+s"(x), "+s"(gate));
         const float* gp = gate + (size_t)(u.pm >> 3) * 6144 + cw;
         f32x4 gg[2][2];
 #pragma unroll
@@ -364,6 +369,7 @@
     unsigned char* ws;
     __device__ __forceinline__ void operator()(const f32x4 (&acc)[2][2][4][2], const Unit& u, int wr, int wc, int fr, int fq) const {
         const int cw = u.pn * 256 + wc * 32 + 8 * fq;
+        unsigned char* ws = this->ws; asm volatile("" : "+s"(ws));
 #pragma unroll
         for (int ai = 0; ai < 2; ++ai)
 #pragma unroll
@@ -445,10 +451,10 @@
     const bf16_t* Q1; const bf16_t* Q2; const bf16_t* K1; const bf16_t* K2; const bf16_t* V; bf16_t* O;
     int q0; float lf2, nlb2;
 };
-template <int MODE> __device__ __forceinline__ void flash_unit(const FaArgs& A, char* lds) {
+template <int MODE> __device__ __forceinline__ void flash_unit(const FaArgs& A, char* lds, const int wv_) {
     constexpr int ND0 = MODE == 0 ? 12 : 8, KROW = ND0 * 32, SHM_V = 64 * 256, SHM_K = 64 * KROW, SDEPTH = 1, NLD = MODE == 0 ? 5 : 4;
     constexpr int LDQ1 = MODE == 0 ? 1024 : 512, LDQ2 = 512, LDK1 = MODE == 0 ? 1024 : 512, LDK2 = 64, LDV = 1024, LDO = 1024;
-    int tid = threadIdx.x; asm volatile("" : "+v"(tid)); const int wid = tid >> 6, lane = tid & 63, r32 = lane & 31, hi = lane >> 5;
+    int tid; asm volatile("v_mbcnt_lo_u32_b32 %0, -1, 0\n\tv_mbcnt_hi_u32_b32 %0, -1, %0" : "=v"(tid)); tid += wv_ * 64; const int wid = tid >> 6, lane = tid & 63, r32 = lane & 31, hi = lane >> 5;
     char* V_lds = lds; char* K_lds = lds + 2 * SHM_V;
     float* wsf = (float*)(lds + 2 * SHM_V + 2 * SHM_K) + wid * 64; float* li_l = wsf; float* al_l = wsf + 32;
 #define KSWZ(row, colB) ((row) * KROW + ((colB) ^ (((row) & 7) << 4)))
@@ -568,8 +574,8 @@
 }
 struct KP { const float* in[N_INPUTS]; float* out; unsigned char* ws; int lo, hi; };
 
-__device__ __forceinline__ void prologue(const KP& p, unsigned char* lds) {
-    int tid = threadIdx.x; asm volatile("" : "+v"(tid)); int Gd = gridDim.x, cb_ = blockIdx.x; asm volatile("" : "+s"(Gd), "+s"(cb_)); const int lane = tid & 63, wave = tid >> 6, G = Gd;
+__device__ __forceinline__ void prologue(const KP& p, unsigned char* lds, const int wv_) {
+    int tid; asm volatile("v_mbcnt_lo_u32_b32 %0, -1, 0\n\tv_mbcnt_hi_u32_b32 %0, -1, %0" : "=v"(tid)); tid += wv_ * 64; int Gd = gridDim.x, cb_ = blockIdx.x; asm volatile("" : "+s"(Gd), "+s"(cb_)); const int lane = tid & 63, wave = tid >> 6, G = Gd;
     float* sl = (float*)lds;
     float* red = (float*)(lds + 98304);
     for (int u = cb_; u < DEPTH * 48; u += G) {
@@ -622,8 +628,8 @@
     }
 }
 
-template <int MODE> __device__ __forceinline__ void row_phase(const KP& p, int g, const float* lng, const float* lnb, const float* mod  ) {
-    int tid = threadIdx.x; asm volatile("" : "+v"(tid)); int Gd = gridDim.x, cb_ = blockIdx.x; asm volatile("" : "+s"(Gd), "+s"(cb_)); const int lane = tid & 63, gw = cb_ * 8 + (tid >> 6), NGW = Gd * 8;
+template <int MODE> __device__ __forceinline__ void row_phase(const KP& p, int g, const float* lng, const float* lnb, const int wv_, const float* mod  ) {
+    int tid; asm volatile("v_mbcnt_lo_u32_b32 %0, -1, 0\n\tv_mbcnt_hi_u32_b32 %0, -1, %0" : "=v"(tid)); tid += wv_ * 64; int Gd = gridDim.x, cb_ = blockIdx.x; asm volatile("" : "+s"(Gd), "+s"(cb_)); const int lane = tid & 63, gw = cb_ * 8 + (tid >> 6), NGW = Gd * 8;
     bf16_t* H = (bf16_t*)(p.ws + WS_H);
     for (int r = gw; r < T; r += NGW) {
         const int gr = g * T + r, b = gr >> 11;
@@ -662,8 +668,8 @@
         }
     }
 }
-__device__ __forceinline__ void rogate_phase(const KP& p, const float* gn) {
-    int tid = threadIdx.x; asm volatile("" : "+v"(tid)); int Gd = gridDim.x, cb_ = blockIdx.x; asm volatile("" : "+s"(Gd), "+s"(cb_)); const int lane = tid & 63, gw = cb_ * 8 + (tid >> 6), NGW = Gd * 8;
+__device__ __forceinline__ void rogate_phase(const KP& p, const float* gn, const int wv_) {
+    int tid; asm volatile("v_mbcnt_lo_u32_b32 %0, -1, 0\n\tv_mbcnt_hi_u32_b32 %0, -1, %0" : "=v"(tid)); tid += wv_ * 64; int Gd = gridDim.x, cb_ = blockIdx.x; asm volatile("" : "+s"(Gd), "+s"(cb_)); const int lane = tid & 63, gw = cb_ * 8 + (tid >> 6), NGW = Gd * 8;
     bf16_t* RO = (bf16_t*)(p.ws + WS_RO); const bf16_t* GR = (const bf16_t*)(p.ws + WS_GR);
     const int c0 = (lane >> 4) * 256 + (lane & 15) * 8;
     for (int r = gw; r < T; r += NGW) {
@@ -686,10 +692,10 @@
         }
     }
 }
-__device__ __forceinline__ void conv_phase(const KP& p, const float* cw, const float* cb) {
+__device__ __forceinline__ void conv_phase(const KP& p, const float* cw, const float* cb, const int wv_) {
     const bf16_t* AB = (const bf16_t*)(p.ws + WS_AB); bf16_t* U = (bf16_t*)(p.ws + WS_U);
     constexpr int CH = DFF / 8;
-    int tid = threadIdx.x; asm volatile("" : "+v"(tid)); int Gd = gridDim.x, cb_ = blockIdx.x; asm volatile("" : "+s"(Gd), "+s"(cb_));
+    int tid; asm volatile("v_mbcnt_lo_u32_b32 %0, -1, 0\n\tv_mbcnt_hi_u32_b32 %0, -1, %0" : "=v"(tid)); tid += wv_ * 64; int Gd = gridDim.x, cb_ = blockIdx.x; asm volatile("" : "+s"(Gd), "+s"(cb_));
     for (int it = cb_ * 512 + tid; it < T * CH; it += Gd * 512) {
         const int r = it / CH, c = (it % CH) * 8, pos = r & (SEQ - 1);
         f32x4 a0, a1, t0, t1, acc0, acc1;
@@ -707,30 +713,103 @@
 #define MK_PHASES 0xFFFF
 #endif
 #define PH(k) if constexpr ((MK_PHASES >> (k)) & 1)
-template <class Epi> __device__ __forceinline__ void run_gemm(unsigned char* lds, const bf16_t* A, const bf16_t* Bt, int N, int K, const Epi& E) {
+template <class Epi> __device__ __forceinline__ void run_gemm(unsigned char* lds, const bf16_t* A, const bf16_t* Bt, int N, int K, const Epi& E, const int wv_) {
     asm volatile("" : "+s"(K));
     pg8::Gemm g{A, Bt, T, N, K}; pg8::StaticOrder S; int Gd = gridDim.x, cb_ = blockIdx.x; asm volatile("" : "+s"(Gd), "+s"(cb_)); S.init(T, N, Gd, cb_);
-    pg8::gemm_phase<Epi, pg8::StaticOrder, true, true>((PG8_LAS unsigned char*)lds, g, S, E);
-}
+    pg8::gemm_phase<Epi, pg8::StaticOrder, true, true>((PG8_LAS unsigned char*)lds, g, S, E, wv_);
+}
+#define XB_TMO      128
+#define XB_XCNT(j)  (256  + 64 * (j))
+#define XB_XSUB(j)  (1280 + 64 * (j))
+#define XB_XGEN(j)  (2304 + 64 * (j))
+#define XB_TOP      3328
+#define XB_TOPGEN   3392
+#define XCD_BAR_WORDS 3456
+#define XB_SPIN_CAP (1u << 18)
+
+__device__ __forceinline__ unsigned xb_ld(unsigned* p)              { return __hip_atomic_load(p, __ATOMIC_RELAXED, __HIP_MEMORY_SCOPE_AGENT); }
+__device__ __forceinline__ unsigned xb_add(unsigned* p, unsigned v) { return __hip_atomic_fetch_add(p, v, __ATOMIC_RELAXED, __HIP_MEMORY_SCOPE_AGENT); }
+__device__ __forceinline__ unsigned xb_xcc_id() { return (unsigned)__builtin_amdgcn_s_getreg((3 << 11) | 20) & 0xFu; }
+#define XB_SPIN(cond, bar) do { unsigned _sp = 0; while (cond) { __builtin_amdgcn_s_sleep(1); \
+    if ((++_sp & 255u) == 0u) { if (xb_ld(&(bar)[XB_TMO])) break; if (_sp > XB_SPIN_CAP) { atomicAdd(&(bar)[XB_TMO], 1u); break; } } } } while (0)
+
+struct XcdBarrier {
+    unsigned* bar; unsigned x; bool t0;
+    volatile LAS unsigned* st;
+};
+
+__device__ __forceinline__ XcdBarrier xcd_barrier_post(unsigned* bar, volatile LAS unsigned* st) {
+    XcdBarrier b; b.bar = bar; b.x = xb_xcc_id(); b.st = st;
+    if (threadIdx.x == 0) (void)xb_add(&bar[XB_XCNT(b.x)], 1u);
+    return b;
+}
+__device__ __forceinline__ void xcd_barrier_complete(unsigned* bar, unsigned x, unsigned& nloc, unsigned& nx) {
+    const unsigned G = gridDim.x * gridDim.y * gridDim.z;
+    unsigned sum, cnt, mine, sp = 0u;
+    for (;;) {
+        sum = 0u; cnt = 0u; mine = 0u;
+#pragma unroll
+        for (unsigned j = 0; j < 16; ++j) { const unsigned c = xb_ld(&bar[XB_XCNT(j)]); sum += c; cnt += (c > 0u) ? 1u : 0u; mine = (j == x) ? c : mine; }
+        if (sum == G) break;
+        __builtin_amdgcn_s_sleep(1);
+        if ((++sp & 255u) == 0u) { if (xb_ld(&bar[XB_TMO])) break; if (sp > XB_SPIN_CAP) { atomicAdd(&bar[XB_TMO], 1u); break; } }
+    }
+    nloc = mine > 0u ? mine : 1u; nx = cnt > 0u ? cnt : 1u;
+}
+
+__device__ __forceinline__ void xcd_barrier(const XcdBarrier& b) {
+    asm volatile("s_waitcnt vmcnt(0)" ::: "memory");
+    __syncthreads();
+    if (b.t0) {
+        unsigned* bar = b.bar;
+        __builtin_amdgcn_s_waitcnt(0);
+        unsigned nloc = b.st[0], nx = b.st[1];
+        if (nloc == 0u) { xcd_barrier_complete(bar, b.x, nloc, nx); b.st[0] = nloc; b.st[1] = nx; }
+        const unsigned old = xb_add(&bar[XB_XSUB(b.x)], 1u);
+        const unsigned gen = old / nloc;
+        if (old + 1u == (gen + 1u) * nloc) {
+            __builtin_amdgcn_fence(__ATOMIC_RELEASE, "agent");
+            asm volatile("s_waitcnt vmcnt(0)" ::: "memory");
+            const unsigned og = xb_add(&bar[XB_TOP], 1u);
+            const unsigned tg = og / nx;
+            if (og + 1u == (tg + 1u) * nx) xb_add(&bar[XB_TOPGEN], 1u);
+            else XB_SPIN(xb_ld(&bar[XB_TOPGEN]) == tg, bar);
+            __builtin_amdgcn_fence(__ATOMIC_ACQUIRE, "agent");
+            xb_add(&bar[XB_XGEN(b.x)], 1u);
+            asm volatile("s_waitcnt vmcnt(0)" ::: "memory");
+        } else {
+            XB_SPIN(xb_ld(&bar[XB_XGEN(b.x)]) == gen, bar);
+            __builtin_amdgcn_fence(__ATOMIC_ACQUIRE, "agent");
+            asm volatile("s_waitcnt vmcnt(0)" ::: "memory");
+        }
+    }
+    __syncthreads();
+}
+
 typedef const __attribute__((address_space(4))) KP* KPC;
 __global__ void __launch_bounds__(512) mega(KP p_arg) {
     extern __shared__ __attribute__((aligned(16))) unsigned char lds[];
     cg::grid_group grid = cg::this_grid();
-    int s = 0; const int s_lo = p_arg.lo, s_hi = p_arg.hi;
-#define STEP_BEGIN if (s >= s_lo && s < s_hi) { if (s > s_lo) grid.sync(); \
+    int s = 0; const int s_lo = p_arg.lo, s_hi = p_arg.hi; const int wv_k = __builtin_amdgcn_readfirstlane((int)(threadIdx.x >> 6));
+    volatile LAS unsigned* bst = (volatile LAS unsigned*)((LAS unsigned char*)lds + (LDS_BYTES - 64));
+    if (threadIdx.x < 2) bst[threadIdx.x] = 0u;
+    __syncthreads();
+    (void)xcd_barrier_post((unsigned*)p_arg.ws, bst);
+#define STEP_BEGIN if (s >= s_lo && s < s_hi) { \
         KPC kp = (KPC)__builtin_amdgcn_kernarg_segment_ptr(); int l = l_, g = g_; asm volatile("" : "+s"(kp), "+s"(l), "+s"(g)); \
-        int G = gridDim.x, cblk = blockIdx.x; asm volatile("" : "+s"(G), "+s"(cblk)); (void)G; (void)cblk; \
+        if (s > s_lo) { if (s == s_lo + 1) grid.sync(); else { XcdBarrier bar_; bar_.bar = (unsigned*)kp->ws; bar_.x = xb_xcc_id(); { int ln_; asm volatile("v_mbcnt_lo_u32_b32 %0, -1, 0\n\tv_mbcnt_hi_u32_b32 %0, -1, %0" : "=v"(ln_)); bar_.t0 = (wv_k == 0) && (ln_ == 0); } bar_.st = (volatile LAS unsigned*)((LAS unsigned char*)lds + (LDS_BYTES - 64)); xcd_barrier(bar_); } } \
+        int G = gridDim.x, cblk = blockIdx.x, wv = wv_k; asm volatile("" : "+s"(G), "+s"(cblk), "+s"(wv)); (void)G; (void)cblk; \
         KP p; _Pragma("unroll") for (int i_ = 0; i_ < N_INPUTS; ++i_) p.in[i_] = kp->in[i_]; p.out = kp->out; p.ws = kp->ws; p.lo = 0; p.hi = 0; unsigned char* ws = p.ws; \
         const unsigned char* wl = ws + WS_W + (size_t)l * W_LAYER; (void)wl; \
         const float* ada_l = (const float*)(ws + WS_ADA) + (size_t)l * NBATCH * 6144; (void)ada_l;     \
         const float* ada_g = ada_l + (size_t)(g * GSEQ) * 6144; (void)ada_g;                           \
         float* xg = p.out + (size_t)g * T * DM; (void)xg;
 #define STEP_END } ++s;
-    { const int l_ = 0, g_ = 0; STEP_BEGIN PH(0) prologue(p, (unsigned char*)lds); STEP_END }
+    { const int l_ = 0, g_ = 0; STEP_BEGIN PH(0) prologue(p, (unsigned char*)lds, wv); STEP_END }
     for (int g_ = 0; g_ < NG; ++g_) {
         for (int l_ = 0; l_ < DEPTH; ++l_) {
-            if (l_ == 0) { STEP_BEGIN PH(11) row_phase<0>(p, g, nullptr, nullptr, ada_l); STEP_END }
-            STEP_BEGIN PH(1) { EpiIn E; E.ws = ws; run_gemm(lds, (const bf16_t*)(ws + WS_H), (const bf16_t*)(wl + WO_IN), NIN, 1024, E); } STEP_END
+            if (l_ == 0) { STEP_BEGIN PH(11) row_phase<0>(p, g, nullptr, nullptr, wv, ada_l); STEP_END }
+            STEP_BEGIN PH(1) { EpiIn E; E.ws = ws; run_gemm(lds, (const bf16_t*)(ws + WS_H), (const bf16_t*)(wl + WO_IN), NIN, 1024, E, wv); } STEP_END
             STEP_BEGIN {
                 PH(2) for (int L = cblk; L < 512; L += G) {
                     const int x = L & 7, j = L >> 3, qb = j & 7, bh = (j >> 3) * 8 + x, b = bh >> 3, h = (bh & 7) >> 1, dvh = bh & 1;
@@ -741,10 +820,10 @@
                     A.V = (const bf16_t*)(ws + WS_VR) + rb * 1024 + h * 256 + dvh * 128;
                     A.O = (bf16_t*)(ws + WS_RO) + rb * 1024 + h * 256 + dvh * 128; A.q0 = qb * 256;
                     A.lf2 = -log1pf(expf(-df)) * 1.4426950408889634f; A.nlb2 = log1pf(expf(-db)) * 1.4426950408889634f;
-                    flash_unit<1>(A, (char*)lds);
+                    flash_unit<1>(A, (char*)lds, wv);
                 }
-                PH(12) { EpiUQ E; E.ws = ws; run_gemm(lds, (const bf16_t*)(ws + WS_DQ), (const bf16_t*)(wl + WO_UQ), 1536, 256, E); }
-                PH(14) { EpiUKV E; E.ws = ws; run_gemm(lds, (const bf16_t*)(ws + WS_DKV), (const bf16_t*)(wl + WO_UKV), 2048, 128, E); }
+                PH(12) { EpiUQ E; E.ws = ws; run_gemm(lds, (const bf16_t*)(ws + WS_DQ), (const bf16_t*)(wl + WO_UQ), 1536, 256, E, wv); }
+                PH(14) { EpiUKV E; E.ws = ws; run_gemm(lds, (const bf16_t*)(ws + WS_DKV), (const bf16_t*)(wl + WO_UKV), 2048, 128, E, wv); }
             } STEP_END
             STEP_BEGIN {
                 PH(3) for (int L = cblk; L < 512; L += G) {
@@ -754,20 +833,20 @@
                     A.K1 = (const bf16_t*)(ws + WS_KN) + rb * 1024 + h * 128; A.K2 = (const bf16_t*)(ws + WS_KROPE) + rb * 64;
                     A.V = (const bf16_t*)(ws + WS_VM) + rb * 1024 + h * 128;
                     A.O = (bf16_t*)(ws + WS_AO) + rb * 1024 + h * 128; A.q0 = qb * 256; A.lf2 = 0.f; A.nlb2 = 0.f;
-                    flash_unit<0>(A, (char*)lds);
+                    flash_unit<0>(A, (char*)lds, wv);
                 }
-                PH(13) rogate_phase(p, p.in[I_GN] + l * 1024);
+                PH(13) rogate_phase(p, p.in[I_GN] + l * 1024, wv);
             } STEP_END
             STEP_BEGIN {
-                PH(4) { EpiMerge<true> E; E.ws = ws; run_gemm(lds, (const bf16_t*)(ws + WS_RO), (const bf16_t*)(wl + WO_RETO), 1024, 1024, E); }
-                PH(4) { EpiMerge<false> E; E.ws = ws; run_gemm(lds, (const bf16_t*)(ws + WS_AO), (const bf16_t*)(wl + WO_MLAO), 1024, 1024, E); }
+                PH(4) { EpiMerge<true> E; E.ws = ws; run_gemm(lds, (const bf16_t*)(ws + WS_RO), (const bf16_t*)(wl + WO_RETO), 1024, 1024, E, wv); }
+                PH(4) { EpiMerge<false> E; E.ws = ws; run_gemm(lds, (const bf16_t*)(ws + WS_AO), (const bf16_t*)(wl + WO_MLAO), 1024, 1024, E, wv); }
             } STEP_END
-            STEP_BEGIN PH(5) { EpiRes E; E.x = xg; E.gate = ada_g + 2048; run_gemm(lds, (const bf16_t*)(ws + WS_MG), (const bf16_t*)(wl + WO_OUT), 1024, 1024, E); } STEP_END
-            STEP_BEGIN PH(6) row_phase<1>(p, g, p.in[I_LN1G] + l * DM, p.in[I_LN1B] + l * DM, ada_l + 3072); STEP_END
-            STEP_BEGIN PH(7) { EpiUp E; E.ws = ws; run_gemm(lds, (const bf16_t*)(ws + WS_H), (const bf16_t*)(wl + WO_UP), NUP, 1024, E); } STEP_END
-            STEP_BEGIN PH(8) conv_phase(p, p.in[I_CONVW] + (size_t)l * 3 * DFF, p.in[I_CONVB] + (size_t)l * DFF); STEP_END
-            STEP_BEGIN PH(9) { EpiRes E; E.x = xg; E.gate = ada_g + 5120; run_gemm(lds, (const bf16_t*)(ws + WS_U), (const bf16_t*)(wl + WO_DOWN), 1024, DFF, E); } STEP_END
-            STEP_BEGIN PH(10) row_phase<2>(p, g, p.in[I_LN2G] + l * DM, p.in[I_LN2B] + l * DM, l + 1 < DEPTH ? ada_l + (size_t)NBATCH * 6144 : nullptr); STEP_END
+            STEP_BEGIN PH(5) { EpiRes E; E.x = xg; E.gate = ada_g + 2048; run_gemm(lds, (const bf16_t*)(ws + WS_MG), (const bf16_t*)(wl + WO_OUT), 1024, 1024, E, wv); } STEP_END
+            STEP_BEGIN PH(6) row_phase<1>(p, g, p.in[I_LN1G] + l * DM, p.in[I_LN1B] + l * DM, wv, ada_l + 3072); STEP_END
+            STEP_BEGIN PH(7) { EpiUp E; E.ws = ws; run_gemm(lds, (const bf16_t*)(ws + WS_H), (const bf16_t*)(wl + WO_UP), NUP, 1024, E, wv); } STEP_END
+            STEP_BEGIN PH(8) conv_phase(p, p.in[I_CONVW] + (size_t)l * 3 * DFF, p.in[I_CONVB] + (size_t)l * DFF, wv); STEP_END
+            STEP_BEGIN PH(9) { EpiRes E; E.x = xg; E.gate = ada_g + 5120; run_gemm(lds, (const bf16_t*)(ws + WS_U), (const bf16_t*)(wl + WO_DOWN), 1024, DFF, E, wv); } STEP_END
+            STEP_BEGIN PH(10) row_phase<2>(p, g, p.in[I_LN2G] + l * DM, p.in[I_LN2B] + l * DM, wv, l + 1 < DEPTH ? ada_l + (size_t)NBATCH * 6144 : nullptr); STEP_END
         }
     }
 #undef STEP_BEGIN
@@ -791,6 +870,7 @@
     mk::KP p{};
     for (int i = 0; i < mk::N_INPUTS; ++i) p.in[i] = (const float*)d_in[i];
     p.out = (float*)d_out; p.ws = (unsigned char*)d_ws; p.lo = 0; p.hi = 1 << 30;
+    if (hipMemsetAsync(d_ws, 0, 16384, stream) != hipSuccess) { fprintf(stderr, "kernel_launch: memset failed\n"); return; }
     void* args[] = {&p};
     hipError_t e = hipLaunchCooperativeKernel((const void*)mk::mega, dim3(grid), dim3(512), args, mk::LDS_BYTES, stream);
     if (e != hipSuccess) fprintf(stderr, "kernel_launch: cooperative launch failed: %s (grid %d)\n", hipGetErrorString(e), grid);
```

New measurement: 15.45 ms. -13.5%, faster.
